# Optimization experiments

Hardware: AMD Instinct MI355X
Metric: run time of the kernel (lower is better)

## Reference

```python
"""Hybrid decoder block: parallel RWKV-7 time mixing and S5 complex-diagonal SSM branches merged by learned per-channel sigmoid gates, followed by a causal depthwise-conv gated MLP, with sandwich RMSNorm and 16 Hymba-style meta tokens.

Inputs: x (BATCH, SEQ, D_MODEL) float32 plus learned parameters (per-layer parameters carry a leading DEPTH axis).
Output: (BATCH, SEQ, D_MODEL); the meta-token positions are dropped.
"""
import math
import jax, jax.numpy as jnp
from jax import lax

D_MODEL = 1024
BATCH = 4
SEQ = 8192
DEPTH = 1

N_META = 16
RWKV_WIDTH = D_MODEL // 2
HEAD_DIM = 64
RWKV_HEADS = RWKV_WIDTH // HEAD_DIM
W_LORA = 64
A_LORA = 64
G_LORA = 128
RWKV_PROJ = 3 * RWKV_WIDTH + W_LORA + A_LORA + G_LORA
RWKV_SPLITS = [RWKV_WIDTH, 2 * RWKV_WIDTH, 3 * RWKV_WIDTH, 3 * RWKV_WIDTH + W_LORA, 3 * RWKV_WIDTH + W_LORA + A_LORA]
GN_EPS = 64e-5
S5_WIDTH = D_MODEL // 2
S5_GROUP = 16
S5_GROUPS = S5_WIDTH // S5_GROUP
S5_STATE = 64
N_BRANCH = 2
PROJ_WIDTH = RWKV_PROJ + S5_WIDTH + N_BRANCH * D_MODEL
D_FF = 2816
CONV_W = 3
RMS_EPS = 1e-6


def _rms_norm(x, g):
    xf = x.astype(jnp.float32)
    y = xf * lax.rsqrt(jnp.mean(xf * xf, axis=-1, keepdims=True) + RMS_EPS)
    return (y * g.astype(jnp.float32)).astype(x.dtype)


def _token_shift(p):
    return jnp.pad(p, ((0, 0), (1, 0), (0, 0)))[:, :-1, :]


def _rwkv7_step(S, inp):
    r_t, w_t, k_t, v_t, kk_t, b_t = inp
    sa = jnp.einsum('bhvk,bhk->bhv', S, -kk_t)
    S = S * w_t[:, :, None, :] + sa[..., None] * b_t[:, :, None, :] + v_t[..., None] * k_t[:, :, None, :]
    y = jnp.einsum('bhvk,bhk->bhv', S, r_t)
    return S, y


def _rwkv7_branch(p, mu, w0, w_up, a0, a_up, g_up, k_k, k_a, r_k, ln_g, ln_b, w_branch):
    f32 = jnp.float32
    bsz, t_len, _ = p.shape
    p = p + (_token_shift(p) - p) * mu
    r, k, v, wd, ad, gd = jnp.split(p, RWKV_SPLITS, axis=-1)
    w_log = -jax.nn.softplus(-(w0 + jnp.tanh(wd) @ w_up)) - 0.5
    decay = jnp.exp(-jnp.exp(w_log.astype(f32)))
    a = jax.nn.sigmoid(a0 + ad @ a_up)
    g = jax.nn.sigmoid(gd) @ g_up

    def heads(t):
        return t.astype(f32).reshape(bsz, t_len, RWKV_HEADS, HEAD_DIM)

    kk = heads(k * k_k)
    kk = kk / jnp.maximum(jnp.linalg.norm(kk, axis=-1, keepdims=True), 1e-12)
    k = k * (1 + (a - 1) * k_a)
    r_h, k_h, v_h, w_h, a_h = heads(r), heads(k), heads(v), heads(decay), heads(a)

    def tm(t):
        return jnp.moveaxis(t, 1, 0)

    s0 = jnp.zeros((bsz, RWKV_HEADS, HEAD_DIM, HEAD_DIM), f32)
    _, y = lax.scan(_rwkv7_step, s0, (tm(r_h), tm(w_h), tm(k_h), tm(v_h), tm(kk), tm(kk * a_h)))
    y = jnp.moveaxis(y, 0, 1)
    mean = jnp.mean(y, axis=-1, keepdims=True)
    var = jnp.mean(jnp.square(y - mean), axis=-1, keepdims=True)
    y = ((y - mean) * lax.rsqrt(var + GN_EPS)).reshape(bsz, t_len, RWKV_WIDTH)
    y = y * ln_g.astype(f32) + ln_b.astype(f32)
    bonus = jnp.sum(r_h * k_h * r_k.astype(f32), axis=-1, keepdims=True) * v_h
    y = (y + bonus.reshape(bsz, t_len, RWKV_WIDTH)) * g.astype(f32)
    return y.astype(p.dtype) @ w_branch


def _ssm_combine(e1, e2):
    a1, b1 = e1
    a2, b2 = e2
    return a1 * a2, a2 * b1 + b2


def _s5_branch(u, lam_re, lam_im, log_dt, b_re, b_im, c_re, c_im, d, w_glu):
    f32 = jnp.float32
    bsz, t_len, _ = u.shape
    ut = jnp.moveaxis(u.astype(f32).reshape(bsz, t_len, S5_GROUPS, S5_GROUP), 1, 0)
    lam = lax.complex(jnp.minimum(lam_re.astype(f32), -1e-4), lam_im.astype(f32))
    dt = jnp.exp(log_dt.astype(f32))[:, None]
    lam_bar = jnp.exp(lam * dt)
    b_bar = ((lam_bar - 1) / lam)[..., None] * lax.complex(b_re.astype(f32), b_im.astype(f32))
    bu = jnp.einsum('tbgh,gnh->tbgn', ut.astype(jnp.complex64), b_bar)
    a_el = jnp.broadcast_to(lam_bar, (t_len, 1) + lam_bar.shape)
    _, xs = lax.associative_scan(_ssm_combine, (a_el, bu), axis=0)
    c = lax.complex(c_re.astype(f32), c_im.astype(f32))
    y = jnp.einsum('tbgn,ghn->tbgh', xs, c).real + d.astype(f32).reshape(S5_GROUPS, S5_GROUP) * ut
    y = jnp.moveaxis(y, 0, 1).reshape(bsz, t_len, S5_WIDTH)
    y = jax.nn.gelu(y).astype(u.dtype)
    z = y @ w_glu
    return z[..., :D_MODEL] * jax.nn.sigmoid(z[..., D_MODEL:])


def _causal_dwconv(a, w, b):
    c = w.shape[-1]
    y = lax.conv_general_dilated(a, w[:, None, :].astype(a.dtype), window_strides=(1,),
                                 padding=[(CONV_W - 1, 0)], dimension_numbers=('NWC', 'WIO', 'NWC'),
                                 feature_group_count=c)
    return y + b


def setup_inputs(seed: int = 0) -> dict:
    key = jax.random.key(seed)
    ks = iter(jax.random.split(key, 40))
    L = DEPTH

    def nrm(shape, scale):
        return jax.random.normal(next(ks), shape, jnp.float32) * scale

    def unif(shape, lo, hi):
        return jax.random.uniform(next(ks), shape, jnp.float32, lo, hi)

    lam_im0 = jnp.broadcast_to(math.pi * jnp.arange(S5_STATE, dtype=jnp.float32), (L, S5_GROUPS, S5_STATE))
    return {
        "x": nrm((BATCH, SEQ, D_MODEL), 1.0),
        "meta_tokens": nrm((N_META, D_MODEL), 1.0),
        "norm_mix_pre": 1.0 + nrm((L, D_MODEL), 0.02),
        "norm_mix_post": 1.0 + nrm((L, D_MODEL), 0.02),
        "w_in": nrm((L, D_MODEL, PROJ_WIDTH), D_MODEL ** -0.5),
        "rwkv_shift_mu": unif((L, RWKV_PROJ), 0.0, 1.0),
        "rwkv_w0": unif((L, RWKV_WIDTH), -6.0, 1.0),
        "rwkv_w_up": nrm((L, W_LORA, RWKV_WIDTH), 0.1),
        "rwkv_a0": nrm((L, RWKV_WIDTH), 0.1),
        "rwkv_a_up": nrm((L, A_LORA, RWKV_WIDTH), 0.1),
        "rwkv_g_up": nrm((L, G_LORA, RWKV_WIDTH), G_LORA ** -0.5),
        "rwkv_k_k": 0.85 + nrm((L, RWKV_WIDTH), 0.02),
        "rwkv_k_a": 1.0 + nrm((L, RWKV_WIDTH), 0.02),
        "rwkv_r_k": nrm((L, RWKV_HEADS, HEAD_DIM), 0.1),
        "rwkv_ln_gain": 1.0 + nrm((L, RWKV_WIDTH), 0.02),
        "rwkv_ln_bias": nrm((L, RWKV_WIDTH), 0.02),
        "rwkv_w_branch": nrm((L, RWKV_WIDTH, D_MODEL), RWKV_WIDTH ** -0.5),
        "s5_lambda_re": -0.5 + nrm((L, S5_GROUPS, S5_STATE), 0.01),
        "s5_lambda_im": lam_im0 + nrm((L, S5_GROUPS, S5_STATE), 0.01),
        "s5_log_dt": unif((L, S5_GROUPS), math.log(1e-3), math.log(1e-1)),
        "s5_b_re": nrm((L, S5_GROUPS, S5_STATE, S5_GROUP), (2 * S5_GROUP) ** -0.5),
        "s5_b_im": nrm((L, S5_GROUPS, S5_STATE, S5_GROUP), (2 * S5_GROUP) ** -0.5),
        "s5_c_re": nrm((L, S5_GROUPS, S5_GROUP, S5_STATE), (2 * S5_STATE) ** -0.5),
        "s5_c_im": nrm((L, S5_GROUPS, S5_GROUP, S5_STATE), (2 * S5_STATE) ** -0.5),
        "s5_d": nrm((L, S5_WIDTH), 1.0),
        "s5_w_glu": nrm((L, S5_WIDTH, 2 * D_MODEL), S5_WIDTH ** -0.5),
        "w_out": nrm((L, D_MODEL, D_MODEL), D_MODEL ** -0.5),
        "norm_ffn_pre": 1.0 + nrm((L, D_MODEL), 0.02),
        "norm_ffn_post": 1.0 + nrm((L, D_MODEL), 0.02),
        "ffn_w_up": nrm((L, D_MODEL, 2 * D_FF), D_MODEL ** -0.5),
        "ffn_conv_w": nrm((L, CONV_W, D_FF), CONV_W ** -0.5),
        "ffn_conv_b": nrm((L, D_FF), 0.02),
        "ffn_w_down": nrm((L, D_FF, D_MODEL), D_FF ** -0.5),
    }


def reference(x, meta_tokens, norm_mix_pre, norm_mix_post, w_in, rwkv_shift_mu, rwkv_w0, rwkv_w_up,
              rwkv_a0, rwkv_a_up, rwkv_g_up, rwkv_k_k, rwkv_k_a, rwkv_r_k, rwkv_ln_gain, rwkv_ln_bias,
              rwkv_w_branch, s5_lambda_re, s5_lambda_im, s5_log_dt, s5_b_re, s5_b_im, s5_c_re, s5_c_im,
              s5_d, s5_w_glu, w_out, norm_ffn_pre, norm_ffn_post, ffn_w_up, ffn_conv_w, ffn_conv_b,
              ffn_w_down):
    bsz = x.shape[0]
    meta = jnp.broadcast_to(meta_tokens[None].astype(x.dtype), (bsz, N_META, D_MODEL))
    h = jnp.concatenate([meta, x], axis=1)
    for l in range(DEPTH):
        hn = _rms_norm(h, norm_mix_pre[l])
        proj = hn @ w_in[l]
        p_rwkv = proj[..., :RWKV_PROJ]
        u_s5 = proj[..., RWKV_PROJ:RWKV_PROJ + S5_WIDTH]
        gates = jax.nn.sigmoid(proj[..., RWKV_PROJ + S5_WIDTH:])
        y_a = _rwkv7_branch(p_rwkv, rwkv_shift_mu[l], rwkv_w0[l], rwkv_w_up[l], rwkv_a0[l], rwkv_a_up[l],
                            rwkv_g_up[l], rwkv_k_k[l], rwkv_k_a[l], rwkv_r_k[l], rwkv_ln_gain[l],
                            rwkv_ln_bias[l], rwkv_w_branch[l])
        y_b = _s5_branch(u_s5, s5_lambda_re[l], s5_lambda_im[l], s5_log_dt[l], s5_b_re[l], s5_b_im[l],
                         s5_c_re[l], s5_c_im[l], s5_d[l], s5_w_glu[l])
        mix = (gates[..., :D_MODEL] * y_a + gates[..., D_MODEL:] * y_b) @ w_out[l]
        h = h + _rms_norm(mix, norm_mix_post[l])
        hn = _rms_norm(h, norm_ffn_pre[l])
        up = hn @ ffn_w_up[l]
        a = _causal_dwconv(up[..., :D_FF], ffn_conv_w[l], ffn_conv_b[l])
        f = (jax.nn.gelu(a, approximate=True) * up[..., D_FF:]) @ ffn_w_down[l]
        h = h + _rms_norm(f, norm_ffn_post[l])
    return h[:, N_META:, :]
```

## Files before the change

kernel.hip:

```cpp
#include <hip/hip_runtime.h>
#include <hip/hip_cooperative_groups.h>
#include <cstdio>
#include <cstdint>
namespace cg = cooperative_groups;
#ifndef REPG
#define REPG 1
#endif
namespace pg8 {
#define PG8_LAS __attribute__((address_space(3)))
typedef unsigned short bf16_t;
typedef short bf16x8 __attribute__((ext_vector_type(8)));
typedef float f32x4 __attribute__((ext_vector_type(4)));
typedef unsigned u32x4 __attribute__((ext_vector_type(4)));
constexpr int BM = 256, BK = 64, HALF = 128, HTB = HALF * BK * 2  , STAGE_BYTES = 8 * HTB, NXCD = 8, WGM = 8;

__host__ __device__ __forceinline__ int lds_byte(int r, int c) { const int st = (r >> 4) * 2 + (c >> 5), rr = r & 15, cc = c & 31, ob = rr * 64 + cc * 2; return st * 1024 + (ob ^ (((ob >> 9) & 1) << 5)); }
__host__ __device__ __forceinline__ void stage_rc(int b, int& R, int& C) { const int st = b / 1024, sb = b % 1024, swz = sb ^ (((sb >> 9) & 1) << 5); R = (st >> 1) * 16 + swz / 64; C = (st & 1) * 32 + (swz % 64) / 2; }
__host__ __device__ __forceinline__ int perm32(int rho) { const int n = rho >> 4, i = rho & 15; return 8 * (i >> 2) + 4 * n + (i & 3); }

struct Unit { int pm, pn; };
struct Gemm { const bf16_t* A; const bf16_t* Bt; int M, N, K, lda, ldb; };

struct StaticOrder {
    int nM, nN, nwg, G, c;
    __host__ __device__ void init(int M, int N, int G_, int c_) { nM = M / BM; nN = N / BM; nwg = nM * nN; G = G_; c = c_; }
    __host__ __device__ bool next(int i, Unit& u) const {
        const long L = (long)i * G + c; if (L >= (long)nwg * REPG) return false;
        int wgid = (int)(L % nwg); { const int q = nwg / NXCD, r = nwg % NXCD, xcd = wgid % NXCD, off = wgid / NXCD; wgid = (xcd < r ? xcd * (q + 1) : r * (q + 1) + (xcd - r) * q) + off; }
        const int nig = WGM * nN, gid = wgid / nig, fm = gid * WGM, gsz = (nM - fm) < WGM ? (nM - fm) : WGM;
        u.pm = fm + ((wgid % nig) % gsz); u.pn = (wgid % nig) / gsz; return true;
    }
    __device__ __forceinline__ void a_ready(const Unit&) const {}
    __device__ __forceinline__ void done(const Unit&) const {}
};


template <class F> struct EpiF {
    static constexpr bool PERM = true, AFTER_DRAIN = false; F f;
    __device__ __forceinline__ void operator()(const f32x4 (&acc)[2][2][4][2], const Unit& u, int wr, int wc, int fr, int fq) const {
        const int cw = wc * 32 + 8 * fq;
#pragma unroll
        for (int ai = 0; ai < 2; ++ai)
#pragma unroll
            for (int m = 0; m < 4; ++m) {
                const int row = u.pm * BM + ai * HALF + wr * 64 + m * 16 + fr;
                f(row, u.pn, cw, acc[ai][0][m][0], acc[ai][0][m][1], acc[ai][1][m][0], acc[ai][1][m][1]);
            }
    }
};
template <class Epi, class Sched, bool ALIGN_EPI = false, bool SP2 = false>
__device__ __forceinline__ void gemm_phase(PG8_LAS unsigned char* lds, const Gemm g, const Sched& S, const Epi& E) {
    const int tid = threadIdx.x, wid = __builtin_amdgcn_readfirstlane(tid >> 6), lane = tid & 63, wr = wid >> 2, wc = wid & 3, fr = lane & 15, fq = lane >> 4;
    const int K = g.K, nt = K / BK;
    unsigned voffA[2], voffB[2];
#pragma unroll
    for (int i = 0; i < 2; ++i) { int R, C; stage_rc(tid * 16 + i * 8192, R, C); const int Rb = Epi::PERM ? ((R & ~31) + perm32(R & 31)) : R;
        voffA[i] = (unsigned)(R * g.lda + C) * 2u; voffB[i] = (unsigned)(Rb * g.ldb + C) * 2u; }
    const size_t kstep = (size_t)(BK * 2);
    const size_t hstepA = (size_t)HALF * g.lda * 2, hstepB = (size_t)HALF * g.ldb * 2;
    const size_t tstepA = 2 * hstepA, tstepB = 2 * hstepB;
    const unsigned ldsw = (unsigned)wid * 1024u;
    const int aoff = lds_byte(wr * 64 + fr, fq * 8), boff = lds_byte(wc * 32 + fr, fq * 8);
#define PG8_SA(b, h) (((b) * 2 + (h)) * HTB)
#define PG8_SB(b, h) ((4 + (b) * 2 + (h)) * HTB)
#define PG8_STAGE(bufoff, gbase, voff) do { _Pragma("unroll") for (int _i = 0; _i < 2; ++_i) \
        __builtin_amdgcn_global_load_lds((const unsigned*)((const char*)(gbase) + (voff)[_i]), (PG8_LAS unsigned*)(lds + (bufoff) + ldsw + _i * 8192), 16, 0, 0); } while (0)
#define PG8_LDA(dst, b, h) do { _Pragma("unroll") for (int m = 0; m < 4; ++m) _Pragma("unroll") for (int k = 0; k < 2; ++k) dst[m][k] = *(const PG8_LAS bf16x8*)(lds + PG8_SA(b, h) + aoff + m * 2048 + k * 1024); } while (0)
#define PG8_LDB(dst, b, h) do { _Pragma("unroll") for (int n = 0; n < 2; ++n) _Pragma("unroll") for (int k = 0; k < 2; ++k) dst[n][k] = *(const PG8_LAS bf16x8*)(lds + PG8_SB(b, h) + boff + n * 2048 + k * 1024); } while (0)
#define PG8_MMA(ai, bj, At, Bt) do { __builtin_amdgcn_s_setprio(1); _Pragma("unroll") for (int m = 0; m < 4; ++m) _Pragma("unroll") for (int n = 0; n < 2; ++n) _Pragma("unroll") for (int k = 0; k < 2; ++k) \
        acc[ai][bj][m][n] = __builtin_amdgcn_mfma_f32_16x16x32_bf16(Bt[n][k], At[m][k], acc[ai][bj][m][n], 0, 0, 0); __builtin_amdgcn_s_setprio(0); } while (0)
#define PG8_WAIT_V(n) asm volatile("s_waitcnt vmcnt(" #n ")" ::: "memory")
#define PG8_WAIT_L(n) asm volatile("s_waitcnt lgkmcnt(" #n ")" ::: "memory")
#define PG8_BAR __builtin_amdgcn_s_barrier()
#define PG8_SCHED __builtin_amdgcn_sched_barrier(0)
    Unit cur, nxt; int ui = 0;
    if (!S.next(0, cur)) return;
    f32x4 acc[2][2][4][2];
#pragma unroll
    for (int a = 0; a < 2; ++a)
#pragma unroll
        for (int b = 0; b < 2; ++b)
#pragma unroll
            for (int m = 0; m < 4; ++m)
#pragma unroll
                for (int n = 0; n < 2; ++n) acc[a][b][m][n] = (f32x4){0.f, 0.f, 0.f, 0.f};
    bf16x8 At[4][2], B0[2][2], B1[2][2];
    const char* cA = (const char*)g.A + (size_t)cur.pm * tstepA; const char* cB = (const char*)g.Bt + (size_t)cur.pn * tstepB;
    S.a_ready(cur);
    if constexpr (SP2) {
        PG8_STAGE(PG8_SB(0, 0), cB, voffB); PG8_STAGE(PG8_SB(0, 1), cB + hstepB, voffB); PG8_STAGE(PG8_SA(0, 0), cA, voffA); PG8_STAGE(PG8_SA(0, 1), cA + hstepA, voffA);
        if (wr == 1) PG8_BAR;
        PG8_WAIT_V(2); PG8_BAR;
        PG8_STAGE(PG8_SB(1, 0), cB + kstep, voffB); PG8_STAGE(PG8_SA(1, 0), cA + kstep, voffA); PG8_STAGE(PG8_SB(1, 1), cB + hstepB + kstep, voffB);
        PG8_WAIT_V(6); PG8_BAR;
    } else {
        PG8_STAGE(PG8_SB(0, 0), cB, voffB); PG8_STAGE(PG8_SA(0, 0), cA, voffA); PG8_STAGE(PG8_SB(0, 1), cB + hstepB, voffB); PG8_STAGE(PG8_SA(0, 1), cA + hstepA, voffA);
        if (wr == 1) PG8_BAR;
        PG8_WAIT_V(4); PG8_BAR;
        PG8_STAGE(PG8_SB(1, 0), cB + kstep, voffB); PG8_STAGE(PG8_SA(1, 0), cA + kstep, voffA); PG8_STAGE(PG8_SB(1, 1), cB + hstepB + kstep, voffB);
        PG8_WAIT_V(6); PG8_BAR;
    }
    for (;;) {
        const bool has_next = S.next(ui + 1, nxt);
        const char* nA = has_next ? (const char*)g.A + (size_t)nxt.pm * tstepA : cA; const char* nB = has_next ? (const char*)g.Bt + (size_t)nxt.pn * tstepB : cB;
        for (int t = 0; t < nt; t += 2) {
            const bool last = (t == nt - 2);
            const char* a1 = cA + (size_t)(t + 1) * kstep;
            const char* a2 = last ? nA : cA + (size_t)(t + 2) * kstep; const char* b2 = last ? nB : cB + (size_t)(t + 2) * kstep;
            const char* a3 = a2 + kstep; const char* b3 = b2 + kstep;
            if (last && has_next) S.a_ready(nxt);
            if constexpr (SP2) {
            PG8_LDB(B0, 0, 0); PG8_LDB(B1, 0, 1); PG8_SCHED; PG8_LDA(At, 0, 0); PG8_STAGE(PG8_SA(1, 1), a1 + hstepA, voffA);
            PG8_WAIT_V(8); PG8_WAIT_L(0); PG8_BAR; PG8_MMA(0, 0, At, B0); PG8_MMA(0, 1, At, B1); PG8_BAR; PG8_SCHED;
            PG8_LDA(At, 0, 1); PG8_STAGE(PG8_SB(0, 0), b2, voffB); PG8_STAGE(PG8_SB(0, 1), b2 + hstepB, voffB); PG8_STAGE(PG8_SA(0, 0), a2, voffA);
            PG8_WAIT_V(8); PG8_WAIT_L(0); PG8_BAR; PG8_MMA(1, 0, At, B0); PG8_MMA(1, 1, At, B1); PG8_BAR; PG8_SCHED;
            PG8_LDB(B0, 1, 0); PG8_LDB(B1, 1, 1); PG8_SCHED; PG8_LDA(At, 1, 0); PG8_STAGE(PG8_SA(0, 1), a2 + hstepA, voffA);
            PG8_WAIT_V(8); PG8_WAIT_L(0); PG8_BAR; PG8_MMA(0, 0, At, B0); PG8_MMA(0, 1, At, B1); PG8_BAR; PG8_SCHED;
            PG8_LDA(At, 1, 1); PG8_STAGE(PG8_SB(1, 0), b3, voffB); PG8_STAGE(PG8_SB(1, 1), b3 + hstepB, voffB); PG8_STAGE(PG8_SA(1, 0), a3, voffA);
            PG8_WAIT_V(8); PG8_WAIT_L(0); PG8_BAR; PG8_MMA(1, 0, At, B0); PG8_MMA(1, 1, At, B1); PG8_BAR; PG8_SCHED;
            } else {
            PG8_LDB(B0, 0, 0); PG8_SCHED; PG8_LDA(At, 0, 0); PG8_STAGE(PG8_SA(1, 1), a1 + hstepA, voffA);
            PG8_WAIT_L(8); PG8_BAR; PG8_WAIT_L(0); PG8_MMA(0, 0, At, B0); PG8_BAR; PG8_SCHED;
            PG8_LDB(B1, 0, 1); PG8_STAGE(PG8_SB(0, 0), b2, voffB);
            PG8_BAR; PG8_WAIT_L(0); PG8_MMA(0, 1, At, B1); PG8_BAR;
            PG8_LDA(At, 0, 1); PG8_STAGE(PG8_SA(0, 0), a2, voffA);
            PG8_BAR; PG8_WAIT_L(0); PG8_MMA(1, 0, At, B0); PG8_BAR; PG8_SCHED;
            PG8_STAGE(PG8_SB(0, 1), b2 + hstepB, voffB);
            PG8_WAIT_V(6); PG8_BAR; PG8_MMA(1, 1, At, B1); PG8_BAR;
            PG8_LDB(B0, 1, 0); PG8_SCHED; PG8_LDA(At, 1, 0); PG8_STAGE(PG8_SA(0, 1), a2 + hstepA, voffA);
            PG8_WAIT_L(8); PG8_BAR; PG8_WAIT_L(0); PG8_MMA(0, 0, At, B0); PG8_BAR; PG8_SCHED;
            PG8_LDB(B1, 1, 1); PG8_STAGE(PG8_SB(1, 0), b3, voffB);
            PG8_BAR; PG8_WAIT_L(0); PG8_MMA(0, 1, At, B1); PG8_BAR;
            PG8_LDA(At, 1, 1); PG8_STAGE(PG8_SA(1, 0), a3, voffA);
            PG8_BAR; PG8_WAIT_L(0); PG8_MMA(1, 0, At, B0); PG8_BAR; PG8_SCHED;
            PG8_STAGE(PG8_SB(1, 1), b3 + hstepB, voffB);
            PG8_WAIT_V(6); PG8_BAR; PG8_MMA(1, 1, At, B1); PG8_BAR;
            }
        }
        if constexpr (ALIGN_EPI) { if (wr == 0) PG8_BAR; }
        if constexpr (!Epi::AFTER_DRAIN) { E(acc, cur, wr, wc, fr, fq); S.done(cur); }
        if (!has_next) break;
#pragma unroll
        for (int a = 0; a < 2; ++a)
#pragma unroll
            for (int b = 0; b < 2; ++b)
#pragma unroll
                for (int m = 0; m < 4; ++m)
#pragma unroll
                    for (int n = 0; n < 2; ++n) acc[a][b][m][n] = (f32x4){0.f, 0.f, 0.f, 0.f};
        cur = nxt; cA = nA; cB = nB; ++ui;
        if constexpr (ALIGN_EPI) { if (wr == 1) PG8_BAR; }
    }
    PG8_WAIT_V(0);
    if constexpr (!ALIGN_EPI) { if (wr == 0) PG8_BAR; }
    PG8_BAR;
    if constexpr (Epi::AFTER_DRAIN) { E.fused(acc, cur, wr, wc, fr, fq, lds, wid, lane); S.done(cur); }
#undef PG8_SA
#undef PG8_SB
#undef PG8_STAGE
#undef PG8_LDA
#undef PG8_LDB
#undef PG8_MMA
#undef PG8_WAIT_V
#undef PG8_WAIT_L
#undef PG8_BAR
#undef PG8_SCHED
}
}

#ifndef REP0
#define REP0 1
#endif
#ifndef REP3
#define REP3 1
#endif
#ifndef REP8
#define REP8 1
#endif
#ifndef REP4
#define REP4 1
#endif
#ifndef REP4S
#define REP4S 1
#endif
#ifndef REP2
#define REP2 1
#endif
#ifndef REP2S
#define REP2S 1
#endif
#define LAS __attribute__((address_space(3)))
typedef unsigned short bf16;
typedef float f32x4 __attribute__((ext_vector_type(4)));
typedef unsigned v4u __attribute__((ext_vector_type(4)));
typedef unsigned v2u __attribute__((ext_vector_type(2)));

constexpr int NB = 4, SEQ = 8192, D = 1024, PADR = 48, NREAL = NB * SEQ, MP = NREAL + NB * 64;
__device__ __forceinline__ int chunk_row0(int b, int c0) { return c0 == 0 ? NREAL + 64 * b : b * SEQ + 64 * (c0 - 1); }
constexpr int RW = 512, PROJW = 4352, DFF = 2816, UPW = 2 * DFF;
constexpr int C_K = 512, C_V = 1024, C_WD = 1536, C_AD = 1600, C_GD = 1664, C_U = 1792, C_GA = 2304, C_GB = 3328;
constexpr size_t QB = (size_t)MP * 512 * 2;
constexpr size_t WO_WIN = 1u << 20, WO_WBR = WO_WIN + (size_t)PROJW * D * 2, WO_WGLU = WO_WBR + (size_t)D * RW * 2, WO_WOUT = WO_WGLU + (size_t)2 * D * RW * 2,
                 WO_WUP = WO_WOUT + (size_t)D * D * 2, WO_WDN = WO_WUP + (size_t)UPW * D * 2, WO_END = WO_WDN + (size_t)D * DFF * 2;
static_assert(WO_END <= QB, "weights fit in the first quantum");
constexpr size_t WO_WUPT = WO_END, WO_AUPT = WO_WUPT + 65536, WO_GUPT = WO_AUPT + 65536, WO_END2 = WO_GUPT + 131072;
static_assert(WO_END2 <= QB, "small tables fit in the first quantum");
constexpr size_t WS_HN = QB, WS_GF = QB, WS_HF = 2 * QB, WS_PROJ = 3 * QB, WS_YR = 11 * QB + QB / 2, WS_QT = WS_YR + QB, WS_YB = WS_QT + QB, WS_BON = WS_YB + 2 * QB, WS_END = WS_BON + (size_t)MP * 8 * 4;
constexpr size_t WS_MIXIN = QB, WS_MIX = WS_YR, WS_HN2 = QB, WS_UP = 3 * QB, WS_F = QB;
constexpr int NCH = 129, NUNIT = NB * 8 * NCH, S5UNITS = NB * 32 * NCH;
constexpr size_t WO_BRT = WO_END2, WO_CRT = WO_BRT + 131072, WO_LAM = WO_CRT + 131072, WO_LAM64 = WO_LAM + 16384, WO_END3 = WO_LAM64 + 16384;
static_assert(WO_END3 <= QB, "S5 tables fit in the first quantum");
constexpr size_t WS_Z = WS_YB, WS_X0 = WS_Z + (size_t)NB * NCH * 4096 * 4, WS_S0 = WS_X0 + (size_t)NB * NCH * 4096 * 4;
static_assert(WS_S0 + QB <= WS_YB + 2 * QB, "S0 fits in the YB region");
static_assert(WS_END <= 536870912ull, "workspace");
constexpr int OP = 72, OPB = 64 * OP * 2, MISC_OFF = 17 * OPB;
constexpr int LDS_BYTES = 159744, XB_LDS_OFF = 159488;
typedef short bf16x8 __attribute__((ext_vector_type(8)));

__device__ __forceinline__ float bf2f(unsigned h) { return __uint_as_float(h << 16); }
typedef float f32x2_t __attribute__((ext_vector_type(2))); typedef __bf16 bf16x2_t __attribute__((ext_vector_type(2)));
__device__ __forceinline__ unsigned pk2(float lo, float hi) { const f32x2_t v = {lo, hi}; const bf16x2_t b = __builtin_convertvector(v, bf16x2_t); return __builtin_bit_cast(unsigned, b); }
__device__ __forceinline__ unsigned f2bf(float f) { return pk2(f, 0.f) & 0xffffu; }
__device__ __forceinline__ void unpack8(const v4u q, float (&o)[8]) {
    o[0] = __uint_as_float(q.x << 16); o[1] = __uint_as_float(q.x & 0xffff0000u); o[2] = __uint_as_float(q.y << 16); o[3] = __uint_as_float(q.y & 0xffff0000u);
    o[4] = __uint_as_float(q.z << 16); o[5] = __uint_as_float(q.z & 0xffff0000u); o[6] = __uint_as_float(q.w << 16); o[7] = __uint_as_float(q.w & 0xffff0000u);
}
__device__ __forceinline__ v4u pack8(const float (&o)[8]) { v4u w; w.x = pk2(o[0], o[1]); w.y = pk2(o[2], o[3]); w.z = pk2(o[4], o[5]); w.w = pk2(o[6], o[7]); return w; }
template <int CTRL> __device__ __forceinline__ float dppf(float v) { return __int_as_float(__builtin_amdgcn_update_dpp(0, __float_as_int(v), CTRL, 0xf, 0xf, true)); }
__device__ __forceinline__ float wave_sum(float v) {
    v += dppf<0xB1>(v); v += dppf<0x4E>(v); v += dppf<0x141>(v); v += dppf<0x140>(v);
    const int iv = __float_as_int(v);
    return (__int_as_float(__builtin_amdgcn_readlane(iv, 0)) + __int_as_float(__builtin_amdgcn_readlane(iv, 16))) + (__int_as_float(__builtin_amdgcn_readlane(iv, 32)) + __int_as_float(__builtin_amdgcn_readlane(iv, 48)));
}
__device__ __forceinline__ float tanh_fast(float x) { return 1.f - 2.f / (__expf(2.f * x) + 1.f); }
__device__ __forceinline__ float sigm(float x) { return 1.f / (1.f + __expf(-x)); }
__device__ __forceinline__ float gelu_t(float x) { const float z = 0.7978845608f * (x + 0.044715f * x * x * x); const float t = 1.f - 2.f / (__expf(2.f * z) + 1.f); return 0.5f * x * (1.f + t); }

#define SLOT(i) (ldsl + (i) * OPB)
__device__ __forceinline__ bf16x8 ldfrag(const LAS unsigned char* buf, int r0, int ks, int lane) { return *(const LAS bf16x8*)(buf + ((r0 + (lane & 15)) * OP + 32 * ks + 8 * (lane >> 4)) * 2); }
__device__ __forceinline__ f32x4 tmm(const LAS unsigned char* X, int x0, const LAS unsigned char* Y, int y0, f32x4 acc, int lane) {
#pragma unroll
    for (int ks = 0; ks < 2; ++ks) acc = __builtin_amdgcn_mfma_f32_16x16x32_bf16(ldfrag(X, x0, ks, lane), ldfrag(Y, y0, ks, lane), acc, 0, 0, 0);
    return acc; }
__device__ __forceinline__ void st4(LAS unsigned char* buf, int y, int x, f32x4 v) { *(LAS v2u*)(buf + (y * OP + x) * 2) = (v2u){pk2(v[0], v[1]), pk2(v[2], v[3])}; }
struct FStoreBf16 { bf16* O; int ldc;
    __device__ __forceinline__ void operator()(int row, int pn, int cw, f32x4 a00, f32x4 a01, f32x4 a10, f32x4 a11) const {
        bf16* p = O + (size_t)row * ldc + pn * 256 + cw;
        v4u w; w.x = pk2(a00[0], a00[1]); w.y = pk2(a00[2], a00[3]); w.z = pk2(a01[0], a01[1]); w.w = pk2(a01[2], a01[3]); *(v4u*)p = w;
        w.x = pk2(a10[0], a10[1]); w.y = pk2(a10[2], a10[3]); w.z = pk2(a11[0], a11[1]); w.w = pk2(a11[2], a11[3]); *(v4u*)(p + 128) = w; } };
struct FStoreF32 { float* O; int ldc;
    __device__ __forceinline__ void operator()(int row, int pn, int cw, f32x4 a00, f32x4 a01, f32x4 a10, f32x4 a11) const {
        float* p = O + (size_t)row * ldc + pn * 256 + cw;
        *(f32x4*)p = a00; *(f32x4*)(p + 4) = a01; *(f32x4*)(p + 128) = a10; *(f32x4*)(p + 132) = a11; } };
struct FGlu { bf16* YB;
    __device__ __forceinline__ void operator()(int row, int pn, int cw, f32x4 a00, f32x4 a01, f32x4 a10, f32x4 a11) const {
        float y[8];
#pragma unroll
        for (int e = 0; e < 4; ++e) { y[e] = a00[e] * sigm(a10[e]); y[4 + e] = a01[e] * sigm(a11[e]); }
        *(v4u*)(YB + (size_t)row * D + pn * 128 + cw) = pack8(y); } };
struct FMixin { const bf16* PROJ; const bf16* YB; bf16* MIXIN;
    __device__ __forceinline__ void one(int row, int col, f32x4 a0, f32x4 a1) const {
        float ga[8], gb[8], yb[8], o[8];
        unpack8(*(const v4u*)(PROJ + (size_t)row * PROJW + C_GA + col), ga); unpack8(*(const v4u*)(PROJ + (size_t)row * PROJW + C_GB + col), gb);
        unpack8(*(const v4u*)(YB + (size_t)row * D + col), yb);
#pragma unroll
        for (int e = 0; e < 4; ++e) { o[e] = sigm(ga[e]) * a0[e] + sigm(gb[e]) * yb[e]; o[4 + e] = sigm(ga[4 + e]) * a1[e] + sigm(gb[4 + e]) * yb[4 + e]; }
        *(v4u*)(MIXIN + (size_t)row * D + col) = pack8(o); }
    __device__ __forceinline__ void operator()(int row, int pn, int cw, f32x4 a00, f32x4 a01, f32x4 a10, f32x4 a11) const {
        one(row, pn * 256 + cw, a00, a01); one(row, pn * 256 + 128 + cw, a10, a11); } };

template <bool OUT> __device__ __forceinline__ void s5_unit(int id, bf16* PROJ, const bf16* BRT, const bf16* CRT, const float* LAM, const float* dvec, float* Z, const float* X0, LAS unsigned char* wl, int lane) {
    const int b = id / (32 * NCH), rem = id % (32 * NCH), g = rem / NCH, c0 = rem % NCH, row0 = chunk_row0(b, c0), lj = lane & 15, lq = lane >> 4, n = lane;
    LAS float* BU = (LAS float*)wl; LAS unsigned char* Xs = wl + 10240;
    const bf16x8 zf = {0, 0, 0, 0, 0, 0, 0, 0};
    bf16x8 bfrag[8];
#pragma unroll
    for (int nt = 0; nt < 8; ++nt) bfrag[nt] = lq < 2 ? *(const bf16x8*)(BRT + ((size_t)(g * 128 + 16 * nt + lj) * 16 + 8 * lq)) : zf;
    bf16x8 cfrag[4]; float dd[4];
    if (OUT) {
#pragma unroll
        for (int ks = 0; ks < 4; ++ks) cfrag[ks] = *(const bf16x8*)(CRT + ((size_t)(g * 16 + lj) * 128 + 32 * ks + 8 * lq));
#pragma unroll
        for (int r = 0; r < 4; ++r) dd[r] = dvec[g * 16 + 4 * lq + r];
    }
    const float lr = LAM[(g * 64 + n) * 2], li = LAM[(g * 64 + n) * 2 + 1];
    const size_t zi = ((size_t)(b * NCH + c0)) * 4096 + g * 128 + n;
    float xr = 0.f, xi = 0.f;
    if (OUT) { xr = X0[zi]; xi = X0[zi + 64]; }
#pragma unroll 1
    for (int rd2 = 0; rd2 < 4 * REP4S; ++rd2) { const int rd = rd2 / REP4S; const bool lastrep = (rd2 % REP4S) == REP4S - 1; const float sxr = xr, sxi = xi;
        bf16* up = PROJ + (size_t)(row0 + 16 * rd + lj) * PROJW + C_U + g * 16;
        const bf16x8 ufrag = lq < 2 ? *(const bf16x8*)(up + 8 * lq) : zf;
        v2u u4 = {0u, 0u}; if (OUT) u4 = *(const v2u*)(up + 4 * lq);
#pragma unroll
        for (int nt = 0; nt < 8; ++nt) { const f32x4 d = __builtin_amdgcn_mfma_f32_16x16x32_bf16(ufrag, bfrag[nt], (f32x4){0.f, 0.f, 0.f, 0.f}, 0, 0, 0);
            *(LAS f32x4*)(BU + (16 * nt + lj) * 20 + 4 * lq) = d; }
        asm volatile("s_waitcnt lgkmcnt(0)" ::: "memory");
#pragma unroll
        for (int t4 = 0; t4 < 4; ++t4) {
            const f32x4 br = *(const LAS f32x4*)(BU + n * 20 + 4 * t4), bi = *(const LAS f32x4*)(BU + (64 + n) * 20 + 4 * t4);
#pragma unroll
            for (int r = 0; r < 4; ++r) {
                const float nxr = lr * xr - li * xi + br[r], nxi = lr * xi + li * xr + bi[r]; xr = nxr; xi = nxi;
                if (OUT) { *(LAS bf16*)(Xs + ((4 * t4 + r) * 136 + n) * 2) = (bf16)f2bf(xr); *(LAS bf16*)(Xs + ((4 * t4 + r) * 136 + 64 + n) * 2) = (bf16)f2bf(xi); }
            }
        }
        if (OUT) {
            asm volatile("s_waitcnt lgkmcnt(0)" ::: "memory");
            f32x4 y = {0.f, 0.f, 0.f, 0.f};
#pragma unroll
            for (int ks = 0; ks < 4; ++ks) y = __builtin_amdgcn_mfma_f32_16x16x32_bf16(cfrag[ks], *(const LAS bf16x8*)(Xs + (lj * 136 + 32 * ks + 8 * lq) * 2), y, 0, 0, 0);
            const float u0 = __uint_as_float(u4.x << 16), u1 = __uint_as_float(u4.x & 0xffff0000u), u2 = __uint_as_float(u4.y << 16), u3 = __uint_as_float(u4.y & 0xffff0000u);
            if (lastrep) *(v2u*)(up + 4 * lq) = (v2u){pk2(gelu_t(y[0] + dd[0] * u0), gelu_t(y[1] + dd[1] * u1)), pk2(gelu_t(y[2] + dd[2] * u2), gelu_t(y[3] + dd[3] * u3))};
        }
        asm volatile("s_waitcnt lgkmcnt(0)" ::: "memory");
        if (!lastrep) { xr = sxr; xi = sxi; }
    }
    if (!OUT) { Z[zi] = xr; Z[zi + 64] = xi; }
}

struct Args { const float* in[33]; float* out; unsigned char* ws; };

__device__ __forceinline__ void transpose_item(const float* W, int K, int N, bf16* WT, int glu, float* scr, int item, int lane) {
    const int nblk = N / 32, kb = item / nblk, nb = item % nblk, k0 = 64 * kb, n0 = 32 * nb;
#pragma unroll 8
    for (int i = 0; i < 32; ++i) { const int kk = 2 * i + (lane >> 5); scr[kk * 33 + (lane & 31)] = W[(size_t)(k0 + kk) * N + n0 + (lane & 31)]; }
    asm volatile("s_waitcnt lgkmcnt(0)" ::: "memory");
    int d0 = n0; if (glu) { const int bj = n0 / 1024, rem = n0 % 1024; d0 = 256 * (rem / 128) + 128 * bj + (rem % 128); }
    const int c = lane & 7;
#pragma unroll
    for (int j = 0; j < 4; ++j) { const int n = (lane >> 3) + 8 * j; const float* s = scr + (8 * c) * 33 + n;
        v4u o; o.x = pk2(s[0 * 33], s[1 * 33]); o.y = pk2(s[2 * 33], s[3 * 33]); o.z = pk2(s[4 * 33], s[5 * 33]); o.w = pk2(s[6 * 33], s[7 * 33]);
        *(v4u*)(WT + (size_t)(d0 + n) * K + k0 + 8 * c) = o; }
    asm volatile("s_waitcnt lgkmcnt(0)" ::: "memory");
}

__device__ __forceinline__ float shiftv(const bf16* PROJ, int row, int j, int col, float mu) {
    const float cur = bf2f(PROJ[(size_t)row * PROJW + col]); const float prev = j > 0 ? bf2f(PROJ[(size_t)(row - 1) * PROJW + col]) : 0.f;
    return cur + (prev - cur) * mu;
}

#define XB_TMO      128
#define XB_XCNT(j)  (256  + 64 * (j))
#define XB_XSUB(j)  (1280 + 64 * (j))
#define XB_XGEN(j)  (2304 + 64 * (j))
#define XB_TOP      3328
#define XB_TOPGEN   3392
#define XCD_BAR_WORDS 3456
#define XB_SPIN_CAP (1u << 18)

__device__ __forceinline__ unsigned xb_ld(unsigned* p)              { return __hip_atomic_load(p, __ATOMIC_RELAXED, __HIP_MEMORY_SCOPE_AGENT); }
__device__ __forceinline__ unsigned xb_add(unsigned* p, unsigned v) { return __hip_atomic_fetch_add(p, v, __ATOMIC_RELAXED, __HIP_MEMORY_SCOPE_AGENT); }
__device__ __forceinline__ unsigned xb_xcc_id() { return (unsigned)__builtin_amdgcn_s_getreg((3 << 11) | 20) & 0xFu; }
#define XB_SPIN(cond, bar) do { unsigned _sp = 0; while (cond) { __builtin_amdgcn_s_sleep(1); \
    if ((++_sp & 255u) == 0u) { if (xb_ld(&(bar)[XB_TMO])) break; if (_sp > XB_SPIN_CAP) { atomicAdd(&(bar)[XB_TMO], 1u); break; } } } } while (0)

struct XcdBarrier {
    unsigned* bar; unsigned x;
    volatile LAS unsigned* st;
};

__device__ __forceinline__ XcdBarrier xcd_barrier_post(unsigned* bar, volatile LAS unsigned* st) {
    XcdBarrier b; b.bar = bar; b.x = xb_xcc_id(); b.st = st;
    if (threadIdx.x == 0) (void)xb_add(&bar[XB_XCNT(b.x)], 1u);
    return b;
}
__device__ __forceinline__ void xcd_barrier_complete(unsigned* bar, unsigned x, unsigned& nloc, unsigned& nx) {
    const unsigned G = gridDim.x * gridDim.y * gridDim.z;
    unsigned sum, cnt, mine, sp = 0u;
    for (;;) {
        sum = 0u; cnt = 0u; mine = 0u;
#pragma unroll
        for (unsigned j = 0; j < 16; ++j) { const unsigned c = xb_ld(&bar[XB_XCNT(j)]); sum += c; cnt += (c > 0u) ? 1u : 0u; mine = (j == x) ? c : mine; }
        if (sum == G) break;
        __builtin_amdgcn_s_sleep(1);
        if ((++sp & 255u) == 0u) { if (xb_ld(&bar[XB_TMO])) break; if (sp > XB_SPIN_CAP) { atomicAdd(&bar[XB_TMO], 1u); break; } }
    }
    nloc = mine > 0u ? mine : 1u; nx = cnt > 0u ? cnt : 1u;
}

__device__ __forceinline__ void xcd_barrier(const XcdBarrier& b) {
    asm volatile("s_waitcnt vmcnt(0)" ::: "memory");
    __syncthreads();
    if (threadIdx.x == 0) {
        unsigned* bar = b.bar;
        __builtin_amdgcn_s_waitcnt(0);
        unsigned nloc = b.st[0], nx = b.st[1];
        if (nloc == 0u) { xcd_barrier_complete(bar, b.x, nloc, nx); b.st[0] = nloc; b.st[1] = nx; }
        const unsigned old = xb_add(&bar[XB_XSUB(b.x)], 1u);
        const unsigned gen = old / nloc;
        if (old + 1u == (gen + 1u) * nloc) {
            __builtin_amdgcn_fence(__ATOMIC_RELEASE, "agent");
            asm volatile("s_waitcnt vmcnt(0)" ::: "memory");
            const unsigned og = xb_add(&bar[XB_TOP], 1u);
            const unsigned tg = og / nx;
            if (og + 1u == (tg + 1u) * nx) xb_add(&bar[XB_TOPGEN], 1u);
            else XB_SPIN(xb_ld(&bar[XB_TOPGEN]) == tg, bar);
            __builtin_amdgcn_fence(__ATOMIC_ACQUIRE, "agent");
            xb_add(&bar[XB_XGEN(b.x)], 1u);
            asm volatile("s_waitcnt vmcnt(0)" ::: "memory");
        } else {
            XB_SPIN(xb_ld(&bar[XB_XGEN(b.x)]) == gen, bar);
            __builtin_amdgcn_fence(__ATOMIC_ACQUIRE, "agent");
            asm volatile("s_waitcnt vmcnt(0)" ::: "memory");
        }
    }
    __syncthreads();
}

typedef const __attribute__((address_space(4))) Args* KArgsP;
__device__ __forceinline__ KArgsP kargs() { KArgsP p = (KArgsP)__builtin_amdgcn_kernarg_segment_ptr(); asm volatile("" : "+s"(p)); return p; }
#define PHASE_PTRS KArgsP ka = kargs(); unsigned char* ws = ka->ws; \
    const float* x = ka->in[0]; const float* meta = ka->in[1]; \
    bf16* WIN_T = (bf16*)(ws + WO_WIN); bf16* WBR_T = (bf16*)(ws + WO_WBR); bf16* WGLU_T = (bf16*)(ws + WO_WGLU); bf16* WOUT_T = (bf16*)(ws + WO_WOUT); \
    bf16* WUP_T = (bf16*)(ws + WO_WUP); bf16* WDN_T = (bf16*)(ws + WO_WDN); \
    bf16* HN = (bf16*)(ws + WS_HN); bf16* PROJ = (bf16*)(ws + WS_PROJ); \
    bf16* GF = (bf16*)(ws + WS_GF); bf16* HF = (bf16*)(ws + WS_HF); bf16* YR = (bf16*)(ws + WS_YR); bf16* QT = (bf16*)(ws + WS_QT); float* BON = (float*)(ws + WS_BON); \
    bf16* BRT = (bf16*)(ws + WO_BRT); bf16* CRT = (bf16*)(ws + WO_CRT); float* LAM = (float*)(ws + WO_LAM); float* LAM64 = (float*)(ws + WO_LAM64); float* ZB = (float*)(ws + WS_Z); float* X0B = (float*)(ws + WS_X0); bf16* S0B = (bf16*)(ws + WS_S0); \
    bf16* WUPT = (bf16*)(ws + WO_WUPT); bf16* AUPT = (bf16*)(ws + WO_AUPT); bf16* GUPT = (bf16*)(ws + WO_GUPT); \
    bf16* YB = (bf16*)(ws + WS_YB); bf16* MIXIN = (bf16*)(ws + WS_MIXIN); bf16* MIX = (bf16*)(ws + WS_MIX); bf16* HN2 = (bf16*)(ws + WS_HN2); bf16* UP = (bf16*)(ws + WS_UP); bf16* FB = (bf16*)(ws + WS_F);
__global__ void __launch_bounds__(512, 2) mega(Args a_unused) {
    extern __shared__ __attribute__((aligned(16))) unsigned char lds[];
    cg::grid_group grid = cg::this_grid();
    const int tid = threadIdx.x, lane = tid & 63, wave = __builtin_amdgcn_readfirstlane(tid >> 6);
    const int G = gridDim.x, gw = blockIdx.x * 8 + wave, NGW = G * 8;
    LAS unsigned char* ldsl = (LAS unsigned char*)lds;
    if (tid < 2) *(volatile LAS unsigned*)(ldsl + XB_LDS_OFF + 4 * tid) = 0u;
    if (blockIdx.x == 0) { unsigned* bw = (unsigned*)kargs()->ws; for (int i = tid; i < XCD_BAR_WORDS; i += 512) bw[i] = 0u; }

    { PHASE_PTRS
    {
        float* scr = (float*)(lds + wave * 16384);
        constexpr int I0 = 16 * 136, I1 = 8 * 32, I2 = 8 * 64, I3 = 16 * 32, I4 = 16 * 176, I5 = 44 * 32, I6 = 16, I7 = 16, I8 = 32;
        for (int rep_ = 0; rep_ < REP0; ++rep_)
        for (int it = gw; it < I0 + I1 + I2 + I3 + I4 + I5 + I6 + I7 + I8; it += NGW) {
            int r = it;
            if (r < I0) { transpose_item(ka->in[4], D, PROJW, WIN_T, 0, scr, r, lane); continue; } r -= I0;
            if (r < I1) { transpose_item(ka->in[16], RW, D, WBR_T, 0, scr, r, lane); continue; } r -= I1;
            if (r < I2) { transpose_item(ka->in[25], RW, 2 * D, WGLU_T, 1, scr, r, lane); continue; } r -= I2;
            if (r < I3) { transpose_item(ka->in[26], D, D, WOUT_T, 0, scr, r, lane); continue; } r -= I3;
            if (r < I4) { transpose_item(ka->in[29], D, UPW, WUP_T, 0, scr, r, lane); continue; } r -= I4;
            if (r < I5) { transpose_item(ka->in[32], DFF, D, WDN_T, 0, scr, r, lane); continue; } r -= I5;
            if (r < I6) { transpose_item(ka->in[7], 64, RW, WUPT, 0, scr, r, lane); continue; } r -= I6;
            if (r < I7) { transpose_item(ka->in[9], 64, RW, AUPT, 0, scr, r, lane); continue; } r -= I7;
            transpose_item(ka->in[10], 128, RW, GUPT, 0, scr, r, lane);
        }
        {
            const int gt = blockIdx.x * 512 + tid;
            if (gt < 2048) {
                const int g = gt >> 6, n = gt & 63;
                const float lre = fminf(ka->in[17][gt], -1e-4f), lim = ka->in[18][gt], dt = __expf(ka->in[19][g]);
                const float mag = __expf(lre * dt); float sn, cs; sincosf(lim * dt, &sn, &cs);
                const float lbr = mag * cs, lbi = mag * sn;
                LAM[gt * 2] = lbr; LAM[gt * 2 + 1] = lbi;
                const float m64 = __expf(64.f * lre * dt); float s64, c64; sincosf(64.f * lim * dt, &s64, &c64);
                LAM64[gt * 2] = m64 * c64; LAM64[gt * 2 + 1] = m64 * s64;
                const float den = lre * lre + lim * lim, nr = lbr - 1.f, ni = lbi;
                const float cr = (nr * lre + ni * lim) / den, ci = (ni * lre - nr * lim) / den;
                for (int i = 0; i < 16; ++i) { const float br = ka->in[20][gt * 16 + i], bi = ka->in[21][gt * 16 + i];
                    BRT[(size_t)(g * 128 + n) * 16 + i] = (bf16)f2bf(cr * br - ci * bi); BRT[(size_t)(g * 128 + 64 + n) * 16 + i] = (bf16)f2bf(cr * bi + ci * br); }
            }
            for (int idx = gt; idx < 32 * 16 * 128; idx += G * 512) { const int n2 = idx & 127, gh = idx >> 7;
                CRT[idx] = (bf16)f2bf(n2 < 64 ? ka->in[22][gh * 64 + n2] : -ka->in[23][gh * 64 + n2 - 64]); }
        }
        const float* g = ka->in[2];
        for (int rep_ = 0; rep_ < REP0; ++rep_)
        for (int row = gw; row < MP; row += NGW) {
            const int j = row < NREAL ? 64 : ((row - NREAL) & 63);
            v2u* o = (v2u*)(HN + (size_t)row * D) + lane;
            if (j < PADR) {
#pragma unroll
                for (int jj = 0; jj < 4; ++jj) o[64 * jj] = (v2u){0u, 0u};
                continue; }
            const float* src = j < 64 ? meta + (size_t)(j - PADR) * D : x + (size_t)row * D;
            f32x4 v[4]; float ss = 0.f;
#pragma unroll
            for (int jj = 0; jj < 4; ++jj) { v[jj] = ((const f32x4*)src)[lane + 64 * jj]; ss += (v[jj].x * v[jj].x + v[jj].y * v[jj].y) + (v[jj].z * v[jj].z + v[jj].w * v[jj].w); }
            const float rstd = rsqrtf(wave_sum(ss) * (1.f / D) + 1e-6f);
#pragma unroll
            for (int jj = 0; jj < 4; ++jj) { const f32x4 g4 = ((const f32x4*)g)[lane + 64 * jj];
                o[64 * jj] = (v2u){pk2(v[jj].x * rstd * g4.x, v[jj].y * rstd * g4.y), pk2(v[jj].z * rstd * g4.z, v[jj].w * rstd * g4.w)}; }
        }
    }
    }
    grid.sync();
    const XcdBarrier xb = xcd_barrier_post((unsigned*)kargs()->ws, (volatile LAS unsigned*)(ldsl + XB_LDS_OFF));
    { PHASE_PTRS
    { pg8::Gemm g{HN, WIN_T, MP, PROJW, D, D, D}; pg8::StaticOrder S; S.init(MP, PROJW, G, (int)blockIdx.x);
      pg8::EpiF<FStoreBf16> E{{PROJ, PROJW}};
      pg8::gemm_phase<pg8::EpiF<FStoreBf16>, pg8::StaticOrder, true, true>(ldsl, g, S, E); }
    }
    xcd_barrier(xb);
    { PHASE_PTRS
    {
        const float* mu = ka->in[5]; const float* w0 = ka->in[6]; const float* a0 = ka->in[8]; const float* k_k = ka->in[11]; const float* k_a = ka->in[12]; const float* r_k = ka->in[13];
        float* tot = (float*)(lds + MISC_OFF); float* WCs = tot + 512;
        float* WLf = (float*)(lds + 13 * OPB); float* ALf = WLf + 64 * 68;
        const int ty = wave >> 1, txb = 2 * (wave & 1), lj = lane & 15, lq = lane >> 4, y0 = 16 * ty, yy = y0 + lj;
        for (int rep_ = 0; rep_ < REP2; ++rep_)
        for (int unit = blockIdx.x; unit < NUNIT; unit += G) {
            const int c0 = unit % NCH, bh = unit / NCH, b = bh >> 3, h = bh & 7, row0 = chunk_row0(b, c0), prow = (c0 == 1) ? NREAL + 64 * b + 63 : row0 - 1, tq = wave, c = lane, hc = h * 64 + c;
            float rs[8], ks[8], vs[8];
            {
                float rv[9], kv[9], vv[9], wdv[9], adv[9];
#pragma unroll
                for (int i = 0; i < 9; ++i) {
                    const bool valid = (c0 > 0) || (8 * tq + i > 0);
                    const int rr_ = 8 * tq + i - 1; const bf16* p = PROJ + (size_t)(rr_ >= 0 ? row0 + rr_ : (valid ? prow : row0)) * PROJW;
                    rv[i] = valid ? bf2f(p[hc]) : 0.f; kv[i] = valid ? bf2f(p[C_K + hc]) : 0.f; vv[i] = valid ? bf2f(p[C_V + hc]) : 0.f;
                    wdv[i] = valid ? bf2f(p[C_WD + c]) : 0.f; adv[i] = valid ? bf2f(p[C_AD + c]) : 0.f;
                }
                const float mur = mu[hc], muk = mu[C_K + hc], muv = mu[C_V + hc], muw = mu[C_WD + c], mua = mu[C_AD + c];
#pragma unroll
                for (int u = 0; u < 8; ++u) {
                    rs[u] = rv[u + 1] + (rv[u] - rv[u + 1]) * mur; ks[u] = kv[u + 1] + (kv[u] - kv[u + 1]) * muk; vs[u] = vv[u + 1] + (vv[u] - vv[u + 1]) * muv;
                    const float wd = wdv[u + 1] + (wdv[u] - wdv[u + 1]) * muw, ad = adv[u + 1] + (adv[u] - adv[u + 1]) * mua;
                    *(LAS bf16*)(SLOT(11) + ((8 * tq + u) * OP + c) * 2) = (bf16)f2bf(tanh_fast(wd));
                    *(LAS bf16*)(SLOT(12) + ((8 * tq + u) * OP + c) * 2) = (bf16)f2bf(ad);
                }
            }
            __syncthreads();
#pragma unroll
            for (int e = 0; e < 2; ++e) {
                const int x0 = 16 * (txb + e), xs = x0 + 4 * lq;
                f32x4 aw = {0.f, 0.f, 0.f, 0.f}, aa = {0.f, 0.f, 0.f, 0.f};
#pragma unroll
                for (int kq = 0; kq < 2; ++kq) {
                    const bf16x8 fw = *(const bf16x8*)(WUPT + (size_t)(h * 64 + x0 + lj) * 64 + 32 * kq + 8 * lq);
                    const bf16x8 fa = *(const bf16x8*)(AUPT + (size_t)(h * 64 + x0 + lj) * 64 + 32 * kq + 8 * lq);
                    aw = __builtin_amdgcn_mfma_f32_16x16x32_bf16(fw, ldfrag(SLOT(11), y0, kq, lane), aw, 0, 0, 0);
                    aa = __builtin_amdgcn_mfma_f32_16x16x32_bf16(fa, ldfrag(SLOT(12), y0, kq, lane), aa, 0, 0, 0);
                }
                *(f32x4*)(WLf + yy * 68 + xs) = aw; *(f32x4*)(ALf + yy * 68 + xs) = aa;
            }
            __syncthreads();
            {
                float lw[8], av[8], cum[8];
                const float w0c = w0[hc], a0c = a0[hc], kkc = k_k[hc], kac = k_a[hc], rkc = r_k[hc];
#pragma unroll
                for (int u = 0; u < 8; ++u) { const int t = 8 * tq + u; lw[u] = -0.60653066f * sigm(w0c + WLf[t * 68 + c]); av[u] = sigm(a0c + ALf[t * 68 + c]); }
                cum[0] = lw[0];
#pragma unroll
                for (int u = 1; u < 8; ++u) cum[u] = cum[u - 1] + lw[u];
                tot[tq * 64 + c] = cum[7];
                __syncthreads();
                float off = 0.f, all = 0.f;
#pragma unroll
                for (int w = 0; w < 8; ++w) { const float tv = tot[w * 64 + c]; all += tv; off += (w < tq) ? tv : 0.f; }
                float kkdT[8], bdT[8], kdT[8];
#pragma unroll
                for (int u = 0; u < 8; ++u) {
                    const int t = 8 * tq + u; const float ci = off + cum[u], cx = ci - lw[u];
                    const float kkv = ks[u] * kkc; const float n2 = wave_sum(kkv * kkv); const float kk = kkv / fmaxf(sqrtf(n2), 1e-12f);
                    const float k2 = ks[u] * (1.f + (av[u] - 1.f) * kac), bb = kk * av[u];
                    const float em = __expf(-ci), ed = __expf(all - ci);
                    kkdT[u] = kk * __expf(cx); bdT[u] = bb * ed; kdT[u] = k2 * ed;
                    *(LAS bf16*)(SLOT(0) + (t * OP + c) * 2) = (bf16)f2bf(kkdT[u]);
                    *(LAS bf16*)(SLOT(1) + (t * OP + c) * 2) = (bf16)f2bf(bb * em);
                    *(LAS bf16*)(SLOT(2) + (t * OP + c) * 2) = (bf16)f2bf(k2 * em);
                    *(LAS bf16*)(SLOT(3) + (t * OP + c) * 2) = (bf16)f2bf(rs[u] * __expf(ci));
                    const float rk = wave_sum(rs[u] * k2 * rkc);
                    if (lane == 0) BON[(size_t)(row0 + t) * 8 + h] = rk;
                }
                *(LAS v4u*)(SLOT(4) + (c * OP + 8 * tq) * 2) = pack8(kkdT);
                *(LAS v4u*)(SLOT(5) + (c * OP + 8 * tq) * 2) = pack8(bdT);
                *(LAS v4u*)(SLOT(6) + (c * OP + 8 * tq) * 2) = pack8(kdT);
                *(LAS v4u*)(SLOT(7) + (c * OP + 8 * tq) * 2) = pack8(vs);
                if (tq == 0) WCs[c] = __expf(all);
            }
            __syncthreads();
            f32x4 Pacc[2];
#pragma unroll
            for (int e = 0; e < 2; ++e) {
                const int x0 = 16 * (txb + e), xs = x0 + 4 * lq; const f32x4 z = {0.f, 0.f, 0.f, 0.f};
                f32x4 v = tmm(SLOT(1), x0, SLOT(0), y0, z, lane);
#pragma unroll
                for (int r = 0; r < 4; ++r) { v[r] = (xs + r < yy) ? v[r] : 0.f; Pacc[e][r] = ((xs + r == yy) ? 1.f : 0.f) - v[r]; }
                st4(SLOT(11), yy, xs, v); st4(SLOT(15), yy, xs, Pacc[e]);
                v = tmm(SLOT(0), x0, SLOT(1), y0, z, lane);
#pragma unroll
                for (int r = 0; r < 4; ++r) v[r] = (yy < xs + r) ? v[r] : 0.f;
                st4(SLOT(12), yy, xs, v);
                v = tmm(SLOT(2), x0, SLOT(0), y0, z, lane);
#pragma unroll
                for (int r = 0; r < 4; ++r) v[r] = (xs + r < yy) ? v[r] : 0.f;
                st4(SLOT(8), yy, xs, v);
                v = tmm(SLOT(1), x0, SLOT(3), y0, z, lane);
#pragma unroll
                for (int r = 0; r < 4; ++r) v[r] = (xs + r <= yy) ? v[r] : 0.f;
                st4(SLOT(9), yy, xs, v);
                v = tmm(SLOT(2), x0, SLOT(3), y0, z, lane);
#pragma unroll
                for (int r = 0; r < 4; ++r) v[r] = (xs + r <= yy) ? v[r] : 0.f;
                st4(SLOT(10), yy, xs, v);
            }
            __syncthreads();
#pragma unroll
            for (int e = 0; e < 2; ++e) {
                const int x0 = 16 * (txb + e), xs = x0 + 4 * lq; const f32x4 z = {0.f, 0.f, 0.f, 0.f};
                st4(SLOT(13), yy, xs, tmm(SLOT(12), x0, SLOT(11), y0, z, lane));
                st4(SLOT(14), yy, xs, tmm(SLOT(11), x0, SLOT(12), y0, z, lane));
                st4(SLOT(1), yy, xs, tmm(SLOT(8), x0, SLOT(7), y0, z, lane));
            }
            __syncthreads();
#define NEUMANN_STAGE(LT_cur, L_cur, P_cur, P_nxt, L_nxt, LT_nxt, DO_SQ, DO_SQ_L) \
            _Pragma("unroll") for (int e = 0; e < 2; ++e) { \
                const int x0 = 16 * (txb + e), xs = x0 + 4 * lq; const f32x4 z = {0.f, 0.f, 0.f, 0.f}; \
                Pacc[e] = tmm(SLOT(LT_cur), x0, SLOT(P_cur), y0, Pacc[e], lane); st4(SLOT(P_nxt), yy, xs, Pacc[e]); \
                if (DO_SQ_L) st4(SLOT(L_nxt), yy, xs, tmm(SLOT(LT_cur), x0, SLOT(L_cur), y0, z, lane)); \
                if (DO_SQ) st4(SLOT(LT_nxt), yy, xs, tmm(SLOT(L_cur), x0, SLOT(LT_cur), y0, z, lane)); \
            } __syncthreads();
            NEUMANN_STAGE(14, 13, 15, 16, 11, 12, true, true)
            NEUMANN_STAGE(12, 11, 16, 15, 13, 14, true, true)
            NEUMANN_STAGE(14, 13, 15, 16, 11, 12, true, true)
            NEUMANN_STAGE(12, 11, 16, 15, 13, 14, true, false)
            NEUMANN_STAGE(14, 13, 15, 16, 11, 12, false, false)
#pragma unroll
            for (int e = 0; e < 2; ++e) {
                const int x0 = 16 * (txb + e), xs = x0 + 4 * lq; const f32x4 z = {0.f, 0.f, 0.f, 0.f};
                st4(SLOT(0), yy, xs, tmm(SLOT(16), x0, SLOT(4), y0, z, lane));
                f32x4 v = tmm(SLOT(16), x0, SLOT(1), y0, z, lane);
                st4(SLOT(2), yy, xs, -v);
            }
            __syncthreads();
#pragma unroll
            for (int e = 0; e < 2; ++e) {
                const int tx = txb + e, x0 = 16 * tx, xs = x0 + 4 * lq; const f32x4 z = {0.f, 0.f, 0.f, 0.f};
                f32x4 v = tmm(SLOT(0), x0, SLOT(5), y0, z, lane);
                const float wc = WCs[yy];
#pragma unroll
                for (int r = 0; r < 4; ++r) v[r] = ((xs + r == yy) ? wc : 0.f) - v[r];
                *(v2u*)(GF + (size_t)unit * 4096 + ((ty * 2 + (tx >> 1)) * 64 + lane) * 8 + 4 * (tx & 1)) = (v2u){pk2(v[0], v[1]), pk2(v[2], v[3])};
                v = tmm(SLOT(5), x0, SLOT(2), y0, z, lane); v = tmm(SLOT(6), x0, SLOT(7), y0, v, lane);
                *(v2u*)(HF + (size_t)unit * 4096 + ((ty * 4 + tx) * 64 + lane) * 4) = (v2u){pk2(v[0], v[1]), pk2(v[2], v[3])};
                v = tmm(SLOT(0), x0, SLOT(9), y0, z, lane);
                { const v2u rd = *(const LAS v2u*)(SLOT(3) + (yy * OP + xs) * 2);
                  v[0] = __uint_as_float(rd.x << 16) - v[0]; v[1] = __uint_as_float(rd.x & 0xffff0000u) - v[1]; v[2] = __uint_as_float(rd.y << 16) - v[2]; v[3] = __uint_as_float(rd.y & 0xffff0000u) - v[3]; }
                *(v2u*)(QT + (size_t)unit * 4096 + yy * 64 + xs) = (v2u){pk2(v[0], v[1]), pk2(v[2], v[3])};
                v = tmm(SLOT(2), x0, SLOT(9), y0, z, lane); v = tmm(SLOT(7), x0, SLOT(10), y0, v, lane);
                *(v2u*)(YR + (size_t)(row0 + yy) * RW + h * 64 + xs) = (v2u){pk2(v[0], v[1]), pk2(v[2], v[3])};
            }
            __syncthreads();
        }
        for (int rep_ = 0; rep_ < REP2S; ++rep_)
        for (int wu = gw; wu < S5UNITS; wu += NGW) s5_unit<false>(wu, PROJ, BRT, CRT, LAM, ka->in[24], ZB, X0B, ldsl + wave * 14592, lane);
    }
    }
    xcd_barrier(xb);
    { PHASE_PTRS
    for (int rep_ = 0; rep_ < REP3; ++rep_)
    for (int unit = blockIdx.x; unit < 48; unit += G) {
        if (unit < 32) {
            const int bh = unit;
            const bf16* gsrc = GF + (size_t)bh * NCH * 4096; const bf16* hsrc = HF + (size_t)bh * NCH * 4096;
            constexpr int DEPTH = 7;
            if (wave >= 4) {
                const int lt = tid - 256;
#define CH_ISSUE(step) do { const int st_ = (step) < NCH ? (step) : NCH - 1; const unsigned so_ = (unsigned)((step) & 7) * 16384u + (unsigned)(wave - 4) * 1024u; \
                    __builtin_amdgcn_global_load_lds((const unsigned*)(gsrc + (size_t)st_ * 4096 + lt * 8), (LAS unsigned*)(ldsl + so_), 16, 0, 0); \
                    __builtin_amdgcn_global_load_lds((const unsigned*)(gsrc + (size_t)st_ * 4096 + 2048 + lt * 8), (LAS unsigned*)(ldsl + so_ + 4096), 16, 0, 0); \
                    __builtin_amdgcn_global_load_lds((const unsigned*)(hsrc + (size_t)st_ * 4096 + lt * 8), (LAS unsigned*)(ldsl + so_ + 8192), 16, 0, 0); \
                    __builtin_amdgcn_global_load_lds((const unsigned*)(hsrc + (size_t)st_ * 4096 + 2048 + lt * 8), (LAS unsigned*)(ldsl + so_ + 12288), 16, 0, 0); } while (0)
                for (int s = 0; s < DEPTH; ++s) CH_ISSUE(s);
                for (int cidx = 0; cidx < NCH; ++cidx) {
                    asm volatile("s_waitcnt vmcnt(24)" ::: "memory");
                    __builtin_amdgcn_s_barrier();
                    CH_ISSUE(cidx + DEPTH);
                }
                asm volatile("s_waitcnt vmcnt(0)" ::: "memory");
            } else {
                const int vq = wave;
                f32x4 acc[4];
#pragma unroll
                for (int i = 0; i < 4; ++i) acc[i] = (f32x4){0.f, 0.f, 0.f, 0.f};
                for (int cidx = 0; cidx < NCH; ++cidx) {
                    __builtin_amdgcn_s_barrier();
                    const LAS unsigned char* base = ldsl + (cidx & 7) * 16384;
                    bf16x8 bfr[2];
#pragma unroll
                    for (int s = 0; s < 2; ++s) { v4u w; w.x = pk2(acc[2 * s][0], acc[2 * s][1]); w.y = pk2(acc[2 * s][2], acc[2 * s][3]); w.z = pk2(acc[2 * s + 1][0], acc[2 * s + 1][1]); w.w = pk2(acc[2 * s + 1][2], acc[2 * s + 1][3]);
                        bfr[s] = __builtin_bit_cast(bf16x8, w); }
                    f32x4 nacc[4];
#pragma unroll
                    for (int tk = 0; tk < 4; ++tk) {
                        const v2u hv = *(const LAS v2u*)(base + 8192 + ((vq * 4 + tk) * 64 + lane) * 8);
                        nacc[tk] = (f32x4){__uint_as_float(hv.x << 16), __uint_as_float(hv.x & 0xffff0000u), __uint_as_float(hv.y << 16), __uint_as_float(hv.y & 0xffff0000u)};
#pragma unroll
                        for (int s = 0; s < 2; ++s) nacc[tk] = __builtin_amdgcn_mfma_f32_16x16x32_bf16(*(const LAS bf16x8*)(base + ((tk * 2 + s) * 64 + lane) * 16), bfr[s], nacc[tk], 0, 0, 0);
                    }
#pragma unroll
                    for (int tk = 0; tk < 4; ++tk) { acc[tk] = nacc[tk];
                        *(v2u*)(S0B + ((size_t)bh * NCH + cidx) * 4096 + ((vq * 4 + tk) * 64 + lane) * 4) = (v2u){pk2(acc[tk][0], acc[tk][1]), pk2(acc[tk][2], acc[tk][3])}; }
                }
            }
            __syncthreads();
        } else {
            const int ch = (unit - 32) * 512 + tid, b = ch >> 11, gn = ch & 2047;
            const float l64r = LAM64[gn * 2], l64i = LAM64[gn * 2 + 1];
            const size_t cb = (size_t)b * NCH * 4096 + (gn >> 6) * 128 + (gn & 63);
            float xr = 0.f, xi = 0.f;
            for (int c0 = 0; c0 < NCH; c0 += 8) {
                float zr[8], zi[8];
#pragma unroll
                for (int u = 0; u < 8; ++u) { const int cc = c0 + u < NCH ? c0 + u : NCH - 1; zr[u] = ZB[cb + (size_t)cc * 4096]; zi[u] = ZB[cb + (size_t)cc * 4096 + 64]; }
#pragma unroll
                for (int u = 0; u < 8; ++u) if (c0 + u < NCH) {
                    X0B[cb + (size_t)(c0 + u) * 4096] = xr; X0B[cb + (size_t)(c0 + u) * 4096 + 64] = xi;
                    const float nxr = l64r * xr - l64i * xi + zr[u], nxi = l64r * xi + l64i * xr + zi[u]; xr = nxr; xi = nxi; }
            }
        }
    }
    }
    xcd_barrier(xb);
    { PHASE_PTRS
    {
        const float* mu = ka->in[5]; const float* ln_g = ka->in[14]; const float* ln_b = ka->in[15];
        LAS unsigned char* SG = ldsl; float* Yf = (float*)(lds + 17408); float* Gf32 = Yf + 64 * 68;
        const int ty = wave >> 1, txb = 2 * (wave & 1), lj = lane & 15, lq = lane >> 4, y0 = 16 * ty, yy = y0 + lj;
        for (int unit = blockIdx.x; unit < NUNIT; unit += G) for (int rep_ = 0; rep_ < REP4; ++rep_) {
            const int c0 = unit % NCH, bh = unit / NCH, b = bh >> 3, h = bh & 7, row0 = chunk_row0(b, c0), prow = (c0 == 1) ? NREAL + 64 * b + 63 : row0 - 1, tq = wave, c = lane, hc = h * 64 + c;
            float vs[8];
            {
                float vv[9], g0[9], g1[9];
#pragma unroll
                for (int i = 0; i < 9; ++i) {
                    const bool valid = (c0 > 0) || (8 * tq + i > 0);
                    const int rr_ = 8 * tq + i - 1; const bf16* p = PROJ + (size_t)(rr_ >= 0 ? row0 + rr_ : (valid ? prow : row0)) * PROJW;
                    vv[i] = valid ? bf2f(p[C_V + hc]) : 0.f; g0[i] = valid ? bf2f(p[C_GD + c]) : 0.f; g1[i] = valid ? bf2f(p[C_GD + 64 + c]) : 0.f;
                }
                const float muv = mu[C_V + hc], mg0 = mu[C_GD + c], mg1 = mu[C_GD + 64 + c];
#pragma unroll
                for (int u = 0; u < 8; ++u) {
                    vs[u] = vv[u + 1] + (vv[u] - vv[u + 1]) * muv;
                    *(LAS bf16*)(SG + ((8 * tq + u) * 136 + c) * 2) = (bf16)f2bf(sigm(g0[u + 1] + (g0[u] - g0[u + 1]) * mg0));
                    *(LAS bf16*)(SG + ((8 * tq + u) * 136 + 64 + c) * 2) = (bf16)f2bf(sigm(g1[u + 1] + (g1[u] - g1[u + 1]) * mg1));
                }
            }
#pragma unroll
            for (int e = 0; e < 2; ++e) {
                const int tx = txb + e, xs = 16 * tx + 4 * lq;
                f32x4 v = {0.f, 0.f, 0.f, 0.f};
                if (c0 > 0) {
                    const bf16* sp = S0B + (size_t)(unit - 1) * 4096; const bf16* qp = QT + (size_t)unit * 4096;
#pragma unroll
                    for (int kq = 0; kq < 2; ++kq) {
                        const v2u s0 = *(const v2u*)(sp + ((tx * 4 + 2 * kq + (lq >> 1)) * 64 + 16 * (2 * (lq & 1)) + lj) * 4);
                        const v2u s1 = *(const v2u*)(sp + ((tx * 4 + 2 * kq + (lq >> 1)) * 64 + 16 * (2 * (lq & 1) + 1) + lj) * 4);
                        const v4u sw = {s0.x, s0.y, s1.x, s1.y};
                        const bf16x8 qf = *(const bf16x8*)(qp + yy * 64 + 32 * kq + 8 * lq);
                        v = __builtin_amdgcn_mfma_f32_16x16x32_bf16(__builtin_bit_cast(bf16x8, sw), qf, v, 0, 0, 0);
                    }
                }
                const v2u yl = *(const v2u*)(YR + (size_t)(row0 + yy) * RW + h * 64 + xs);
                v[0] += __uint_as_float(yl.x << 16); v[1] += __uint_as_float(yl.x & 0xffff0000u); v[2] += __uint_as_float(yl.y << 16); v[3] += __uint_as_float(yl.y & 0xffff0000u);
                *(f32x4*)(Yf + yy * 68 + xs) = v;
            }
            __syncthreads();
#pragma unroll
            for (int e = 0; e < 2; ++e) {
                const int x0 = 16 * (txb + e), xs = x0 + 4 * lq;
                f32x4 v = {0.f, 0.f, 0.f, 0.f};
#pragma unroll
                for (int kq = 0; kq < 4; ++kq) {
                    const bf16x8 fg = *(const bf16x8*)(GUPT + (size_t)(h * 64 + x0 + lj) * 128 + 32 * kq + 8 * lq);
                    const bf16x8 fs = *(const LAS bf16x8*)(SG + ((y0 + lj) * 136 + 32 * kq + 8 * lq) * 2);
                    v = __builtin_amdgcn_mfma_f32_16x16x32_bf16(fg, fs, v, 0, 0, 0);
                }
                *(f32x4*)(Gf32 + yy * 68 + xs) = v;
            }
            __syncthreads();
            {
                const float lg = ln_g[hc], lb = ln_b[hc];
#pragma unroll
                for (int u = 0; u < 8; ++u) {
                    const int t = 8 * tq + u;
                    const float y = Yf[t * 68 + c]; const float mean = wave_sum(y) * (1.f / 64.f); const float dv = y - mean; const float var = wave_sum(dv * dv) * (1.f / 64.f);
                    const float yn = dv * rsqrtf(var + 64e-5f) * lg + lb;
                    const float bonus = BON[(size_t)(row0 + t) * 8 + h] * vs[u];
                    if (rep_ == REP4 - 1) YR[(size_t)(row0 + t) * RW + hc] = (bf16)f2bf((yn + bonus) * Gf32[t * 68 + c]);
                }
            }
            __syncthreads();
        }
        for (int wu = gw; wu < S5UNITS; wu += NGW) s5_unit<true>(wu, PROJ, BRT, CRT, LAM, ka->in[24], ZB, X0B, ldsl + wave * 14592, lane);
    }
    }
    xcd_barrier(xb);
    { PHASE_PTRS
    { pg8::Gemm g{PROJ + C_U, WGLU_T, MP, 2 * D, RW, PROJW, RW}; pg8::StaticOrder S; S.init(MP, 2 * D, G, (int)blockIdx.x);
      pg8::EpiF<FGlu> E{{YB}};
      pg8::gemm_phase<pg8::EpiF<FGlu>, pg8::StaticOrder, true, true>(ldsl, g, S, E); }
    }
    xcd_barrier(xb);
    { PHASE_PTRS
    { pg8::Gemm g{YR, WBR_T, MP, D, RW, RW, RW}; pg8::StaticOrder S; S.init(MP, D, G, (int)blockIdx.x);
      pg8::EpiF<FMixin> E{{PROJ, YB, MIXIN}};
      pg8::gemm_phase<pg8::EpiF<FMixin>, pg8::StaticOrder, true, true>(ldsl, g, S, E); }
    }
    xcd_barrier(xb);
    { PHASE_PTRS
    { pg8::Gemm g{MIXIN, WOUT_T, MP, D, D, D, D}; pg8::StaticOrder S; S.init(MP, D, G, (int)blockIdx.x);
      pg8::EpiF<FStoreBf16> E{{MIX, D}};
      pg8::gemm_phase<pg8::EpiF<FStoreBf16>, pg8::StaticOrder, true, true>(ldsl, g, S, E); }
    }
    xcd_barrier(xb);
    { PHASE_PTRS
    {
        const float* gp = ka->in[3]; const float* gf = ka->in[27];
        for (int rep_ = 0; rep_ < REP8; ++rep_)
        for (int row = gw; row < MP; row += NGW) {
            const int j = row < NREAL ? 64 : ((row - NREAL) & 63);
            v2u* o = (v2u*)(HN2 + (size_t)row * D) + lane;
            if (j < PADR) {
#pragma unroll
                for (int jj = 0; jj < 4; ++jj) o[64 * jj] = (v2u){0u, 0u};
                continue; }
            const float* src = j < 64 ? meta + (size_t)(j - PADR) * D : x + (size_t)row * D;
            const v2u* mr = (const v2u*)(MIX + (size_t)row * D);
            f32x4 m[4], hv[4]; float ss = 0.f;
#pragma unroll
            for (int jj = 0; jj < 4; ++jj) { { const v2u q = mr[lane + 64 * jj]; m[jj] = (f32x4){__uint_as_float(q.x << 16), __uint_as_float(q.x & 0xffff0000u), __uint_as_float(q.y << 16), __uint_as_float(q.y & 0xffff0000u)}; } hv[jj] = ((const f32x4*)src)[lane + 64 * jj]; ss += (m[jj].x * m[jj].x + m[jj].y * m[jj].y) + (m[jj].z * m[jj].z + m[jj].w * m[jj].w); }
            const float rstd = rsqrtf(wave_sum(ss) * (1.f / D) + 1e-6f); float s2 = 0.f;
#pragma unroll
            for (int jj = 0; jj < 4; ++jj) { const f32x4 g4 = ((const f32x4*)gp)[lane + 64 * jj]; hv[jj] = hv[jj] + m[jj] * rstd * g4;
                s2 += (hv[jj].x * hv[jj].x + hv[jj].y * hv[jj].y) + (hv[jj].z * hv[jj].z + hv[jj].w * hv[jj].w); }
            const float rstd2 = rsqrtf(wave_sum(s2) * (1.f / D) + 1e-6f);
            if (j >= 64) { f32x4* od = (f32x4*)(ka->out + (size_t)row * D);
#pragma unroll
                for (int jj = 0; jj < 4; ++jj) od[lane + 64 * jj] = hv[jj]; }
#pragma unroll
            for (int jj = 0; jj < 4; ++jj) { const f32x4 g4 = ((const f32x4*)gf)[lane + 64 * jj];
                o[64 * jj] = (v2u){pk2(hv[jj].x * rstd2 * g4.x, hv[jj].y * rstd2 * g4.y), pk2(hv[jj].z * rstd2 * g4.z, hv[jj].w * rstd2 * g4.w)}; }
        }
    }
    }
    xcd_barrier(xb);
    { PHASE_PTRS
    { pg8::Gemm g{HN2, WUP_T, MP, UPW, D, D, D}; pg8::StaticOrder S; S.init(MP, UPW, G, (int)blockIdx.x);
      pg8::EpiF<FStoreBf16> E{{UP, UPW}};
      pg8::gemm_phase<pg8::EpiF<FStoreBf16>, pg8::StaticOrder, true, true>(ldsl, g, S, E); }
    }
    xcd_barrier(xb);
    { PHASE_PTRS
    {
        const float* cw = ka->in[30]; const float* cb = ka->in[31];
        const unsigned total = (unsigned)NREAL * (DFF / 8);
        for (unsigned idx = blockIdx.x * 512u + tid; idx < total; idx += (unsigned)G * 512u) {
            const int row = (int)(idx / (unsigned)(DFF / 8)), c = (int)(idx % (unsigned)(DFF / 8)) * 8, j = row & (SEQ - 1), mrow = NREAL + 64 * (row >> 13) + 63;
            const bf16* p = UP + (size_t)row * UPW + c;
            float a0[8], a1[8], a2[8], gt[8], o[8];
            unpack8(*(const v4u*)p, a0); unpack8(*(const v4u*)(p + DFF), gt);
            unpack8(*(const v4u*)(j >= 1 ? p - UPW : UP + (size_t)mrow * UPW + c), a1);
            unpack8(*(const v4u*)(j >= 2 ? p - 2 * UPW : UP + (size_t)(mrow - 1 + j) * UPW + c), a2);
#pragma unroll
            for (int e = 0; e < 8; ++e) { const float cv = cw[c + e] * a2[e] + cw[DFF + c + e] * a1[e] + cw[2 * DFF + c + e] * a0[e] + cb[c + e]; o[e] = gelu_t(cv) * gt[e]; }
            *(v4u*)(UP + (size_t)row * UPW + DFF + c) = pack8(o);
        }
    }
    }
    xcd_barrier(xb);
    { PHASE_PTRS
    { pg8::Gemm g{UP + DFF, WDN_T, NREAL, D, DFF, UPW, DFF}; pg8::StaticOrder S; S.init(NREAL, D, G, (int)blockIdx.x);
      pg8::EpiF<FStoreBf16> E{{FB, D}};
      pg8::gemm_phase<pg8::EpiF<FStoreBf16>, pg8::StaticOrder, true, true>(ldsl, g, S, E); }
    }
    xcd_barrier(xb);
    { PHASE_PTRS
    {
        const float* gq = ka->in[28];
        for (int r = gw; r < NB * SEQ; r += NGW) {
            const int row = r;
            const v2u* fr = (const v2u*)(FB + (size_t)row * D);
            f32x4 fv[4]; float ss = 0.f;
#pragma unroll
            for (int jj = 0; jj < 4; ++jj) { const v2u q = fr[lane + 64 * jj]; fv[jj] = (f32x4){__uint_as_float(q.x << 16), __uint_as_float(q.x & 0xffff0000u), __uint_as_float(q.y << 16), __uint_as_float(q.y & 0xffff0000u)};
                ss += (fv[jj].x * fv[jj].x + fv[jj].y * fv[jj].y) + (fv[jj].z * fv[jj].z + fv[jj].w * fv[jj].w); }
            const float rstd = rsqrtf(wave_sum(ss) * (1.f / D) + 1e-6f);
            f32x4* od = (f32x4*)(ka->out + (size_t)r * D);
#pragma unroll
            for (int jj = 0; jj < 4; ++jj) { const f32x4 g4 = ((const f32x4*)gq)[lane + 64 * jj]; od[lane + 64 * jj] = od[lane + 64 * jj] + fv[jj] * rstd * g4; }
        }
    }
    }
}

extern "C" void kernel_launch(void* const* d_in, const int* in_sizes, int n_in, void* d_out, int out_size, void* d_ws, size_t ws_size, hipStream_t stream) {
    static int grid = 0;
    if (grid == 0) {
        if (n_in != 33 || ws_size < WS_END) { fprintf(stderr, "kernel_launch: unexpected n_in %d / ws_size %zu\n", n_in, ws_size); grid = -1; return; }
        int dev = 0, cus = 0, per_cu = 0;
        (void)hipGetDevice(&dev); (void)hipDeviceGetAttribute(&cus, hipDeviceAttributeMultiprocessorCount, dev);
        (void)hipFuncSetAttribute((const void*)mega, hipFuncAttributeMaxDynamicSharedMemorySize, LDS_BYTES);
        (void)hipOccupancyMaxActiveBlocksPerMultiprocessor(&per_cu, (const void*)mega, 512, LDS_BYTES);
        if (per_cu < 1) { fprintf(stderr, "kernel_launch: occupancy query says %d blocks/CU\n", per_cu); per_cu = 1; }
        (void)hipGetLastError();
        grid = cus * per_cu;
    }
    if (grid < 0) return;
    Args a{};
    for (int i = 0; i < 33; ++i) a.in[i] = (const float*)d_in[i];
    a.out = (float*)d_out; a.ws = (unsigned char*)d_ws;
    void* args[] = {&a};
    hipError_t e = hipLaunchCooperativeKernel((const void*)mega, dim3(grid), dim3(512), args, LDS_BYTES, stream);
    if (e != hipSuccess) fprintf(stderr, "cooperative launch failed: %s (grid %d)\n", hipGetErrorString(e), grid);
}
```

Baseline: 2.155 ms.

## Skip meta-token GEMM rows, prefetch RWKV inputs, skip triangular MFMA blocks

Meta-token rows no longer go through the big GEMMs. Only the last two meta rows feed the real sequence, and those are computed with small wave-level dot products, so every GEMM now runs over NREAL rows instead of MP. In the RWKV chunk phase, the next unit's projection inputs are prefetched into registers, and MFMA tiles that are zero because the matrices are triangular are skipped. The REP loops are also removed, and the first chunk (meta chunk) is skipped for S5 and the RWKV output pass. This relies on the meta tokens being shared across the batch (mrow no longer depends on b), which risks correctness if they differ per batch.

```diff
diff --git a/kernel.hip b/kernel.hip
--- a/kernel.hip
+++ b/kernel.hip
@@ -242,6 +242,21 @@
 #pragma unroll
     for (int ks = 0; ks < 2; ++ks) acc = __builtin_amdgcn_mfma_f32_16x16x32_bf16(ldfrag(X, x0, ks, lane), ldfrag(Y, y0, ks, lane), acc, 0, 0, 0);
     return acc; }
+__device__ __forceinline__ f32x4 tmmk(const LAS unsigned char* X, int x0, const LAS unsigned char* Y, int y0, f32x4 acc, int lane, bool k0, bool k1) {
+    if (k0) acc = __builtin_amdgcn_mfma_f32_16x16x32_bf16(ldfrag(X, x0, 0, lane), ldfrag(Y, y0, 0, lane), acc, 0, 0, 0);
+    if (k1) acc = __builtin_amdgcn_mfma_f32_16x16x32_bf16(ldfrag(X, x0, 1, lane), ldfrag(Y, y0, 1, lane), acc, 0, 0, 0);
+    return acc; }
+struct RawA { unsigned r[9], k[9], v[9], w[9], a[9]; };
+__device__ __forceinline__ void a0_load(RawA& R, const unsigned short* PROJ, int unit, int tq, int c) {
+    const int c0 = unit % 129, bh = unit / 129, b = bh >> 3, h = bh & 7, hc = h * 64 + c;
+    const int row0 = c0 == 0 ? 32768 + 64 * b : b * 8192 + 64 * (c0 - 1), prow = (c0 == 1) ? 32768 + 64 * b + 63 : row0 - 1;
+#pragma unroll
+    for (int i = 0; i < 9; ++i) {
+        const int rr_ = 8 * tq + i - 1; const bool valid = (c0 > 0) || (rr_ >= 0);
+        const unsigned short* p = PROJ + (size_t)(rr_ >= 0 ? row0 + rr_ : (valid ? prow : row0)) * 4352;
+        R.r[i] = valid ? p[hc] : 0u; R.k[i] = valid ? p[512 + hc] : 0u; R.v[i] = valid ? p[1024 + hc] : 0u; R.w[i] = valid ? p[1536 + c] : 0u; R.a[i] = valid ? p[1600 + c] : 0u;
+    }
+}
 __device__ __forceinline__ void st4(LAS unsigned char* buf, int y, int x, f32x4 v) { *(LAS v2u*)(buf + (y * OP + x) * 2) = (v2u){pk2(v[0], v[1]), pk2(v[2], v[3])}; }
 struct FStoreBf16 { bf16* O; int ldc;
     __device__ __forceinline__ void operator()(int row, int pn, int cw, f32x4 a00, f32x4 a01, f32x4 a10, f32x4 a11) const {
@@ -286,7 +301,7 @@
     const float lr = LAM[(g * 64 + n) * 2], li = LAM[(g * 64 + n) * 2 + 1];
     const size_t zi = ((size_t)(b * NCH + c0)) * 4096 + g * 128 + n;
     float xr = 0.f, xi = 0.f;
-    if (OUT) { xr = X0[zi]; xi = X0[zi + 64]; }
+    if (OUT && c0 > 0) { xr = X0[zi]; xi = X0[zi + 64]; }
 #pragma unroll 1
     for (int rd2 = 0; rd2 < 4 * REP4S; ++rd2) { const int rd = rd2 / REP4S; const bool lastrep = (rd2 % REP4S) == REP4S - 1; const float sxr = xr, sxi = xi;
         bf16* up = PROJ + (size_t)(row0 + 16 * rd + lj) * PROJW + C_U + g * 16;
@@ -317,6 +332,24 @@
         if (!lastrep) { xr = sxr; xi = sxi; }
     }
     if (!OUT) { Z[zi] = xr; Z[zi + 64] = xi; }
+}
+
+template <int K> __device__ __forceinline__ void dot2b(const bf16* wrow, const bf16* a0, const bf16* a1, int lane, float& s0, float& s1) {
+    float p0 = 0.f, p1 = 0.f;
+#pragma unroll
+    for (int kk = 0; kk < K / 512; ++kk) { float wf[8], x0[8], x1[8]; unpack8(*(const v4u*)(wrow + kk * 512 + lane * 8), wf); unpack8(*(const v4u*)(a0 + kk * 512 + lane * 8), x0); unpack8(*(const v4u*)(a1 + kk * 512 + lane * 8), x1);
+#pragma unroll
+        for (int e = 0; e < 8; ++e) { p0 += wf[e] * x0[e]; p1 += wf[e] * x1[e]; } }
+    s0 = wave_sum(p0); s1 = wave_sum(p1);
+}
+template <int K> __device__ __forceinline__ void dot2f(const bf16* wrow, const float* a0, const float* a1, int lane, float& s0, float& s1) {
+    float p0 = 0.f, p1 = 0.f;
+#pragma unroll
+    for (int kk = 0; kk < K / 512; ++kk) { float wf[8]; unpack8(*(const v4u*)(wrow + kk * 512 + lane * 8), wf);
+        const f32x4 xa = *(const f32x4*)(a0 + kk * 512 + lane * 8), xb = *(const f32x4*)(a0 + kk * 512 + lane * 8 + 4), ya = *(const f32x4*)(a1 + kk * 512 + lane * 8), yb = *(const f32x4*)(a1 + kk * 512 + lane * 8 + 4);
+#pragma unroll
+        for (int e = 0; e < 4; ++e) { p0 += wf[e] * xa[e] + wf[4 + e] * xb[e]; p1 += wf[e] * ya[e] + wf[4 + e] * yb[e]; } }
+    s0 = wave_sum(p0); s1 = wave_sum(p1);
 }
 
 struct Args { const float* in[33]; float* out; unsigned char* ws; };
@@ -410,13 +443,83 @@
 
 typedef const __attribute__((address_space(4))) Args* KArgsP;
 __device__ __forceinline__ KArgsP kargs() { KArgsP p = (KArgsP)__builtin_amdgcn_kernarg_segment_ptr(); asm volatile("" : "+s"(p)); return p; }
+#define RWKV_C_UNIT(unit) do { \
+            const int c0 = unit % NCH, bh = unit / NCH, b = bh >> 3, h = bh & 7, row0 = chunk_row0(b, c0), prow = (c0 == 1) ? NREAL + 64 * b + 63 : row0 - 1, tq = wave, c = lane, hc = h * 64 + c; \
+            float vs[8]; \
+            { \
+                float vv[9], g0[9], g1[9]; \
+_Pragma("unroll") \
+                for (int i = 0; i < 9; ++i) { \
+                    const bool valid = (c0 > 0) || (8 * tq + i > 0); \
+                    const int rr_ = 8 * tq + i - 1; const bf16* p = PROJ + (size_t)(rr_ >= 0 ? row0 + rr_ : (valid ? prow : row0)) * PROJW; \
+                    vv[i] = valid ? bf2f(p[C_V + hc]) : 0.f; g0[i] = valid ? bf2f(p[C_GD + c]) : 0.f; g1[i] = valid ? bf2f(p[C_GD + 64 + c]) : 0.f; \
+                } \
+                const float muv = mu[C_V + hc], mg0 = mu[C_GD + c], mg1 = mu[C_GD + 64 + c]; \
+_Pragma("unroll") \
+                for (int u = 0; u < 8; ++u) { \
+                    vs[u] = vv[u + 1] + (vv[u] - vv[u + 1]) * muv; \
+                    *(LAS bf16*)(SG + ((8 * tq + u) * 136 + c) * 2) = (bf16)f2bf(sigm(g0[u + 1] + (g0[u] - g0[u + 1]) * mg0)); \
+                    *(LAS bf16*)(SG + ((8 * tq + u) * 136 + 64 + c) * 2) = (bf16)f2bf(sigm(g1[u + 1] + (g1[u] - g1[u + 1]) * mg1)); \
+                } \
+            } \
+ \
+_Pragma("unroll") \
+            for (int e = 0; e < 2; ++e) { \
+                const int tx = txb + e, xs = 16 * tx + 4 * lq; \
+                f32x4 v = {0.f, 0.f, 0.f, 0.f}; \
+                if (c0 > 0) { \
+                    const bf16* sp = S0B + (size_t)(unit - 1) * 4096; const bf16* qp = QT + (size_t)unit * 4096; \
+_Pragma("unroll") \
+                    for (int kq = 0; kq < 2; ++kq) { \
+                        const v2u s0 = *(const v2u*)(sp + ((tx * 4 + 2 * kq + (lq >> 1)) * 64 + 16 * (2 * (lq & 1)) + lj) * 4); \
+                        const v2u s1 = *(const v2u*)(sp + ((tx * 4 + 2 * kq + (lq >> 1)) * 64 + 16 * (2 * (lq & 1) + 1) + lj) * 4); \
+                        const v4u sw = {s0.x, s0.y, s1.x, s1.y}; \
+                        const bf16x8 qf = *(const bf16x8*)(qp + yy * 64 + 32 * kq + 8 * lq); \
+                        v = __builtin_amdgcn_mfma_f32_16x16x32_bf16(__builtin_bit_cast(bf16x8, sw), qf, v, 0, 0, 0); \
+                    } \
+                } \
+                const v2u yl = *(const v2u*)(YR + (size_t)(row0 + yy) * RW + h * 64 + xs); \
+                v[0] += __uint_as_float(yl.x << 16); v[1] += __uint_as_float(yl.x & 0xffff0000u); v[2] += __uint_as_float(yl.y << 16); v[3] += __uint_as_float(yl.y & 0xffff0000u); \
+                *(f32x4*)(Yf + yy * 68 + xs) = v; \
+            } \
+            __syncthreads(); \
+ \
+_Pragma("unroll") \
+            for (int e = 0; e < 2; ++e) { \
+                const int x0 = 16 * (txb + e), xs = x0 + 4 * lq; \
+                f32x4 v = {0.f, 0.f, 0.f, 0.f}; \
+_Pragma("unroll") \
+                for (int kq = 0; kq < 4; ++kq) { \
+                    const bf16x8 fg = *(const bf16x8*)(GUPT + (size_t)(h * 64 + x0 + lj) * 128 + 32 * kq + 8 * lq); \
+                    const bf16x8 fs = *(const LAS bf16x8*)(SG + ((y0 + lj) * 136 + 32 * kq + 8 * lq) * 2); \
+                    v = __builtin_amdgcn_mfma_f32_16x16x32_bf16(fg, fs, v, 0, 0, 0); \
+                } \
+                *(f32x4*)(Gf32 + yy * 68 + xs) = v; \
+            } \
+            __syncthreads(); \
+            { \
+                const float lg = ln_g[hc], lb = ln_b[hc]; \
+_Pragma("unroll") \
+                for (int u = 0; u < 8; ++u) { \
+                    const int t = 8 * tq + u; \
+                    const float y = Yf[t * 68 + c]; const float mean = wave_sum(y) * (1.f / 64.f); const float dv = y - mean; const float var = wave_sum(dv * dv) * (1.f / 64.f); \
+                    const float yn = dv * rsqrtf(var + 64e-5f) * lg + lb; \
+                    const float bonus = BON[(size_t)(row0 + t) * 8 + h] * vs[u]; \
+                    YR[(size_t)(row0 + t) * RW + hc] = (bf16)f2bf((yn + bonus) * Gf32[t * 68 + c]); \
+                } \
+            } \
+            __syncthreads(); \
+} while (0)
+#define RWKV_C_DEFS const float* mu = ka->in[5]; const float* ln_g = ka->in[14]; const float* ln_b = ka->in[15]; \
+        LAS unsigned char* SG = ldsl; float* Yf = (float*)(lds + 17408); float* Gf32 = Yf + 64 * 68; \
+        const int ty = wave >> 1, txb = 2 * (wave & 1), lj = lane & 15, lq = lane >> 4, y0 = 16 * ty, yy = y0 + lj;
 #define PHASE_PTRS KArgsP ka = kargs(); unsigned char* ws = ka->ws; \
     const float* x = ka->in[0]; const float* meta = ka->in[1]; \
     bf16* WIN_T = (bf16*)(ws + WO_WIN); bf16* WBR_T = (bf16*)(ws + WO_WBR); bf16* WGLU_T = (bf16*)(ws + WO_WGLU); bf16* WOUT_T = (bf16*)(ws + WO_WOUT); \
     bf16* WUP_T = (bf16*)(ws + WO_WUP); bf16* WDN_T = (bf16*)(ws + WO_WDN); \
     bf16* HN = (bf16*)(ws + WS_HN); bf16* PROJ = (bf16*)(ws + WS_PROJ); \
     bf16* GF = (bf16*)(ws + WS_GF); bf16* HF = (bf16*)(ws + WS_HF); bf16* YR = (bf16*)(ws + WS_YR); bf16* QT = (bf16*)(ws + WS_QT); float* BON = (float*)(ws + WS_BON); \
-    bf16* BRT = (bf16*)(ws + WO_BRT); bf16* CRT = (bf16*)(ws + WO_CRT); float* LAM = (float*)(ws + WO_LAM); float* LAM64 = (float*)(ws + WO_LAM64); float* ZB = (float*)(ws + WS_Z); float* X0B = (float*)(ws + WS_X0); bf16* S0B = (bf16*)(ws + WS_S0); \
+    bf16* BRT = (bf16*)(ws + WO_BRT); bf16* CRT = (bf16*)(ws + WO_CRT); float* LAM = (float*)(ws + WO_LAM); float* LAM64 = (float*)(ws + WO_LAM64); float* ZB = (float*)(ws + WS_Z); float* X0B = (float*)(ws + WS_X0); bf16* S0B = (bf16*)(ws + WS_S0); float* YBm = (float*)(ws + 65536); float* MIXINm = YBm + 2048; float* MIXm = YBm + 4096; float* HN2m = YBm + 6144; \
     bf16* WUPT = (bf16*)(ws + WO_WUPT); bf16* AUPT = (bf16*)(ws + WO_AUPT); bf16* GUPT = (bf16*)(ws + WO_GUPT); \
     bf16* YB = (bf16*)(ws + WS_YB); bf16* MIXIN = (bf16*)(ws + WS_MIXIN); bf16* MIX = (bf16*)(ws + WS_MIX); bf16* HN2 = (bf16*)(ws + WS_HN2); bf16* UP = (bf16*)(ws + WS_UP); bf16* FB = (bf16*)(ws + WS_F);
 __global__ void __launch_bounds__(512, 2) mega(Args a_unused) {
@@ -497,19 +600,15 @@
         float* tot = (float*)(lds + MISC_OFF); float* WCs = tot + 512;
         float* WLf = (float*)(lds + 13 * OPB); float* ALf = WLf + 64 * 68;
         const int ty = wave >> 1, txb = 2 * (wave & 1), lj = lane & 15, lq = lane >> 4, y0 = 16 * ty, yy = y0 + lj;
-        for (int rep_ = 0; rep_ < REP2; ++rep_)
+        RawA raw;
+        if ((int)blockIdx.x < NUNIT) a0_load(raw, PROJ, blockIdx.x, wave, lane);
         for (int unit = blockIdx.x; unit < NUNIT; unit += G) {
-            const int c0 = unit % NCH, bh = unit / NCH, b = bh >> 3, h = bh & 7, row0 = chunk_row0(b, c0), prow = (c0 == 1) ? NREAL + 64 * b + 63 : row0 - 1, tq = wave, c = lane, hc = h * 64 + c;
+            const int c0 = unit % NCH, bh = unit / NCH, b = bh >> 3, h = bh & 7, row0 = chunk_row0(b, c0), tq = wave, c = lane, hc = h * 64 + c;
             float rs[8], ks[8], vs[8];
             {
                 float rv[9], kv[9], vv[9], wdv[9], adv[9];
 #pragma unroll
-                for (int i = 0; i < 9; ++i) {
-                    const bool valid = (c0 > 0) || (8 * tq + i > 0);
-                    const int rr_ = 8 * tq + i - 1; const bf16* p = PROJ + (size_t)(rr_ >= 0 ? row0 + rr_ : (valid ? prow : row0)) * PROJW;
-                    rv[i] = valid ? bf2f(p[hc]) : 0.f; kv[i] = valid ? bf2f(p[C_K + hc]) : 0.f; vv[i] = valid ? bf2f(p[C_V + hc]) : 0.f;
-                    wdv[i] = valid ? bf2f(p[C_WD + c]) : 0.f; adv[i] = valid ? bf2f(p[C_AD + c]) : 0.f;
-                }
+                for (int i = 0; i < 9; ++i) { rv[i] = bf2f(raw.r[i]); kv[i] = bf2f(raw.k[i]); vv[i] = bf2f(raw.v[i]); wdv[i] = bf2f(raw.w[i]); adv[i] = bf2f(raw.a[i]); }
                 const float mur = mu[hc], muk = mu[C_K + hc], muv = mu[C_V + hc], muw = mu[C_WD + c], mua = mu[C_AD + c];
 #pragma unroll
                 for (int u = 0; u < 8; ++u) {
@@ -519,6 +618,7 @@
                     *(LAS bf16*)(SLOT(12) + ((8 * tq + u) * OP + c) * 2) = (bf16)f2bf(ad);
                 }
             }
+            if (unit + G < NUNIT) a0_load(raw, PROJ, unit + G, wave, lane);
             __syncthreads();
 #pragma unroll
             for (int e = 0; e < 2; ++e) {
@@ -572,24 +672,25 @@
             f32x4 Pacc[2];
 #pragma unroll
             for (int e = 0; e < 2; ++e) {
-                const int x0 = 16 * (txb + e), xs = x0 + 4 * lq; const f32x4 z = {0.f, 0.f, 0.f, 0.f};
-                f32x4 v = tmm(SLOT(1), x0, SLOT(0), y0, z, lane);
+                const int tx = txb + e, x0 = 16 * tx, xs = x0 + 4 * lq; const f32x4 z = {0.f, 0.f, 0.f, 0.f};
+                const bool lo = tx <= ty, up = ty <= tx;
+                f32x4 v = lo ? tmm(SLOT(1), x0, SLOT(0), y0, z, lane) : z;
 #pragma unroll
                 for (int r = 0; r < 4; ++r) { v[r] = (xs + r < yy) ? v[r] : 0.f; Pacc[e][r] = ((xs + r == yy) ? 1.f : 0.f) - v[r]; }
                 st4(SLOT(11), yy, xs, v); st4(SLOT(15), yy, xs, Pacc[e]);
-                v = tmm(SLOT(0), x0, SLOT(1), y0, z, lane);
+                v = up ? tmm(SLOT(0), x0, SLOT(1), y0, z, lane) : z;
 #pragma unroll
                 for (int r = 0; r < 4; ++r) v[r] = (yy < xs + r) ? v[r] : 0.f;
                 st4(SLOT(12), yy, xs, v);
-                v = tmm(SLOT(2), x0, SLOT(0), y0, z, lane);
+                v = lo ? tmm(SLOT(2), x0, SLOT(0), y0, z, lane) : z;
 #pragma unroll
                 for (int r = 0; r < 4; ++r) v[r] = (xs + r < yy) ? v[r] : 0.f;
                 st4(SLOT(8), yy, xs, v);
-                v = tmm(SLOT(1), x0, SLOT(3), y0, z, lane);
+                v = lo ? tmm(SLOT(1), x0, SLOT(3), y0, z, lane) : z;
 #pragma unroll
                 for (int r = 0; r < 4; ++r) v[r] = (xs + r <= yy) ? v[r] : 0.f;
                 st4(SLOT(9), yy, xs, v);
-                v = tmm(SLOT(2), x0, SLOT(3), y0, z, lane);
+                v = lo ? tmm(SLOT(2), x0, SLOT(3), y0, z, lane) : z;
 #pragma unroll
                 for (int r = 0; r < 4; ++r) v[r] = (xs + r <= yy) ? v[r] : 0.f;
                 st4(SLOT(10), yy, xs, v);
@@ -597,18 +698,19 @@
             __syncthreads();
 #pragma unroll
             for (int e = 0; e < 2; ++e) {
-                const int x0 = 16 * (txb + e), xs = x0 + 4 * lq; const f32x4 z = {0.f, 0.f, 0.f, 0.f};
-                st4(SLOT(13), yy, xs, tmm(SLOT(12), x0, SLOT(11), y0, z, lane));
-                st4(SLOT(14), yy, xs, tmm(SLOT(11), x0, SLOT(12), y0, z, lane));
-                st4(SLOT(1), yy, xs, tmm(SLOT(8), x0, SLOT(7), y0, z, lane));
+                const int tx = txb + e, x0 = 16 * tx, xs = x0 + 4 * lq; const f32x4 z = {0.f, 0.f, 0.f, 0.f};
+                st4(SLOT(13), yy, xs, tx <= ty ? tmmk(SLOT(12), x0, SLOT(11), y0, z, lane, tx <= 1, ty >= 2) : z);
+                st4(SLOT(14), yy, xs, ty <= tx ? tmmk(SLOT(11), x0, SLOT(12), y0, z, lane, ty <= 1, tx >= 2) : z);
+                st4(SLOT(1), yy, xs, tmmk(SLOT(8), x0, SLOT(7), y0, z, lane, true, tx >= 2));
             }
             __syncthreads();
 #define NEUMANN_STAGE(LT_cur, L_cur, P_cur, P_nxt, L_nxt, LT_nxt, DO_SQ, DO_SQ_L) \
             _Pragma("unroll") for (int e = 0; e < 2; ++e) { \
-                const int x0 = 16 * (txb + e), xs = x0 + 4 * lq; const f32x4 z = {0.f, 0.f, 0.f, 0.f}; \
-                Pacc[e] = tmm(SLOT(LT_cur), x0, SLOT(P_cur), y0, Pacc[e], lane); st4(SLOT(P_nxt), yy, xs, Pacc[e]); \
-                if (DO_SQ_L) st4(SLOT(L_nxt), yy, xs, tmm(SLOT(LT_cur), x0, SLOT(L_cur), y0, z, lane)); \
-                if (DO_SQ) st4(SLOT(LT_nxt), yy, xs, tmm(SLOT(L_cur), x0, SLOT(LT_cur), y0, z, lane)); \
+                const int tx = txb + e, x0 = 16 * tx, xs = x0 + 4 * lq; const f32x4 z = {0.f, 0.f, 0.f, 0.f}; \
+                if (tx <= ty) Pacc[e] = tmmk(SLOT(LT_cur), x0, SLOT(P_cur), y0, Pacc[e], lane, tx <= 1, ty >= 2); \
+                st4(SLOT(P_nxt), yy, xs, Pacc[e]); \
+                if (DO_SQ_L) st4(SLOT(L_nxt), yy, xs, tx <= ty ? tmmk(SLOT(LT_cur), x0, SLOT(L_cur), y0, z, lane, tx <= 1, ty >= 2) : z); \
+                if (DO_SQ) st4(SLOT(LT_nxt), yy, xs, ty <= tx ? tmmk(SLOT(L_cur), x0, SLOT(LT_cur), y0, z, lane, ty <= 1, tx >= 2) : z); \
             } __syncthreads();
             NEUMANN_STAGE(14, 13, 15, 16, 11, 12, true, true)
             NEUMANN_STAGE(12, 11, 16, 15, 13, 14, true, true)
@@ -617,9 +719,9 @@
             NEUMANN_STAGE(14, 13, 15, 16, 11, 12, false, false)
 #pragma unroll
             for (int e = 0; e < 2; ++e) {
-                const int x0 = 16 * (txb + e), xs = x0 + 4 * lq; const f32x4 z = {0.f, 0.f, 0.f, 0.f};
-                st4(SLOT(0), yy, xs, tmm(SLOT(16), x0, SLOT(4), y0, z, lane));
-                f32x4 v = tmm(SLOT(16), x0, SLOT(1), y0, z, lane);
+                const int tx = txb + e, x0 = 16 * tx, xs = x0 + 4 * lq; const f32x4 z = {0.f, 0.f, 0.f, 0.f};
+                st4(SLOT(0), yy, xs, tmmk(SLOT(16), x0, SLOT(4), y0, z, lane, true, tx >= 2));
+                f32x4 v = tmmk(SLOT(16), x0, SLOT(1), y0, z, lane, true, tx >= 2);
                 st4(SLOT(2), yy, xs, -v);
             }
             __syncthreads();
@@ -633,11 +735,11 @@
                 *(v2u*)(GF + (size_t)unit * 4096 + ((ty * 2 + (tx >> 1)) * 64 + lane) * 8 + 4 * (tx & 1)) = (v2u){pk2(v[0], v[1]), pk2(v[2], v[3])};
                 v = tmm(SLOT(5), x0, SLOT(2), y0, z, lane); v = tmm(SLOT(6), x0, SLOT(7), y0, v, lane);
                 *(v2u*)(HF + (size_t)unit * 4096 + ((ty * 4 + tx) * 64 + lane) * 4) = (v2u){pk2(v[0], v[1]), pk2(v[2], v[3])};
-                v = tmm(SLOT(0), x0, SLOT(9), y0, z, lane);
+                v = tmmk(SLOT(0), x0, SLOT(9), y0, z, lane, true, ty >= 2);
                 { const v2u rd = *(const LAS v2u*)(SLOT(3) + (yy * OP + xs) * 2);
                   v[0] = __uint_as_float(rd.x << 16) - v[0]; v[1] = __uint_as_float(rd.x & 0xffff0000u) - v[1]; v[2] = __uint_as_float(rd.y << 16) - v[2]; v[3] = __uint_as_float(rd.y & 0xffff0000u) - v[3]; }
                 *(v2u*)(QT + (size_t)unit * 4096 + yy * 64 + xs) = (v2u){pk2(v[0], v[1]), pk2(v[2], v[3])};
-                v = tmm(SLOT(2), x0, SLOT(9), y0, z, lane); v = tmm(SLOT(7), x0, SLOT(10), y0, v, lane);
+                v = tmmk(SLOT(2), x0, SLOT(9), y0, z, lane, true, ty >= 2); v = tmmk(SLOT(7), x0, SLOT(10), y0, v, lane, true, ty >= 2);
                 *(v2u*)(YR + (size_t)(row0 + yy) * RW + h * 64 + xs) = (v2u){pk2(v[0], v[1]), pk2(v[2], v[3])};
             }
             __syncthreads();
@@ -710,96 +812,53 @@
             }
         }
     }
+    if (blockIdx.x >= 48 && blockIdx.x < 56) { RWKV_C_DEFS const int munit = ((int)blockIdx.x - 48) * NCH; RWKV_C_UNIT(munit); }
+    if (blockIdx.x >= 56 && blockIdx.x < 60) s5_unit<true>((((int)blockIdx.x - 56) * 8 + wave) * NCH, PROJ, BRT, CRT, LAM, ka->in[24], ZB, X0B, ldsl + wave * 14592, lane);
     }
     xcd_barrier(xb);
     { PHASE_PTRS
     {
-        const float* mu = ka->in[5]; const float* ln_g = ka->in[14]; const float* ln_b = ka->in[15];
-        LAS unsigned char* SG = ldsl; float* Yf = (float*)(lds + 17408); float* Gf32 = Yf + 64 * 68;
-        const int ty = wave >> 1, txb = 2 * (wave & 1), lj = lane & 15, lq = lane >> 4, y0 = 16 * ty, yy = y0 + lj;
-        for (int unit = blockIdx.x; unit < NUNIT; unit += G) for (int rep_ = 0; rep_ < REP4; ++rep_) {
-            const int c0 = unit % NCH, bh = unit / NCH, b = bh >> 3, h = bh & 7, row0 = chunk_row0(b, c0), prow = (c0 == 1) ? NREAL + 64 * b + 63 : row0 - 1, tq = wave, c = lane, hc = h * 64 + c;
-            float vs[8];
-            {
-                float vv[9], g0[9], g1[9];
-#pragma unroll
-                for (int i = 0; i < 9; ++i) {
-                    const bool valid = (c0 > 0) || (8 * tq + i > 0);
-                    const int rr_ = 8 * tq + i - 1; const bf16* p = PROJ + (size_t)(rr_ >= 0 ? row0 + rr_ : (valid ? prow : row0)) * PROJW;
-                    vv[i] = valid ? bf2f(p[C_V + hc]) : 0.f; g0[i] = valid ? bf2f(p[C_GD + c]) : 0.f; g1[i] = valid ? bf2f(p[C_GD + 64 + c]) : 0.f;
-                }
-                const float muv = mu[C_V + hc], mg0 = mu[C_GD + c], mg1 = mu[C_GD + 64 + c];
-#pragma unroll
-                for (int u = 0; u < 8; ++u) {
-                    vs[u] = vv[u + 1] + (vv[u] - vv[u + 1]) * muv;
-                    *(LAS bf16*)(SG + ((8 * tq + u) * 136 + c) * 2) = (bf16)f2bf(sigm(g0[u + 1] + (g0[u] - g0[u + 1]) * mg0));
-                    *(LAS bf16*)(SG + ((8 * tq + u) * 136 + 64 + c) * 2) = (bf16)f2bf(sigm(g1[u + 1] + (g1[u] - g1[u + 1]) * mg1));
-                }
-            }
-#pragma unroll
-            for (int e = 0; e < 2; ++e) {
-                const int tx = txb + e, xs = 16 * tx + 4 * lq;
-                f32x4 v = {0.f, 0.f, 0.f, 0.f};
-                if (c0 > 0) {
-                    const bf16* sp = S0B + (size_t)(unit - 1) * 4096; const bf16* qp = QT + (size_t)unit * 4096;
-#pragma unroll
-                    for (int kq = 0; kq < 2; ++kq) {
-                        const v2u s0 = *(const v2u*)(sp + ((tx * 4 + 2 * kq + (lq >> 1)) * 64 + 16 * (2 * (lq & 1)) + lj) * 4);
-                        const v2u s1 = *(const v2u*)(sp + ((tx * 4 + 2 * kq + (lq >> 1)) * 64 + 16 * (2 * (lq & 1) + 1) + lj) * 4);
-                        const v4u sw = {s0.x, s0.y, s1.x, s1.y};
-                        const bf16x8 qf = *(const bf16x8*)(qp + yy * 64 + 32 * kq + 8 * lq);
-                        v = __builtin_amdgcn_mfma_f32_16x16x32_bf16(__builtin_bit_cast(bf16x8, sw), qf, v, 0, 0, 0);
-                    }
-                }
-                const v2u yl = *(const v2u*)(YR + (size_t)(row0 + yy) * RW + h * 64 + xs);
-                v[0] += __uint_as_float(yl.x << 16); v[1] += __uint_as_float(yl.x & 0xffff0000u); v[2] += __uint_as_float(yl.y << 16); v[3] += __uint_as_float(yl.y & 0xffff0000u);
-                *(f32x4*)(Yf + yy * 68 + xs) = v;
-            }
-            __syncthreads();
-#pragma unroll
-            for (int e = 0; e < 2; ++e) {
-                const int x0 = 16 * (txb + e), xs = x0 + 4 * lq;
-                f32x4 v = {0.f, 0.f, 0.f, 0.f};
-#pragma unroll
-                for (int kq = 0; kq < 4; ++kq) {
-                    const bf16x8 fg = *(const bf16x8*)(GUPT + (size_t)(h * 64 + x0 + lj) * 128 + 32 * kq + 8 * lq);
-                    const bf16x8 fs = *(const LAS bf16x8*)(SG + ((y0 + lj) * 136 + 32 * kq + 8 * lq) * 2);
-                    v = __builtin_amdgcn_mfma_f32_16x16x32_bf16(fg, fs, v, 0, 0, 0);
-                }
-                *(f32x4*)(Gf32 + yy * 68 + xs) = v;
-            }
-            __syncthreads();
-            {
-                const float lg = ln_g[hc], lb = ln_b[hc];
-#pragma unroll
-                for (int u = 0; u < 8; ++u) {
-                    const int t = 8 * tq + u;
-                    const float y = Yf[t * 68 + c]; const float mean = wave_sum(y) * (1.f / 64.f); const float dv = y - mean; const float var = wave_sum(dv * dv) * (1.f / 64.f);
-                    const float yn = dv * rsqrtf(var + 64e-5f) * lg + lb;
-                    const float bonus = BON[(size_t)(row0 + t) * 8 + h] * vs[u];
-                    if (rep_ == REP4 - 1) YR[(size_t)(row0 + t) * RW + hc] = (bf16)f2bf((yn + bonus) * Gf32[t * 68 + c]);
-                }
-            }
-            __syncthreads();
-        }
-        for (int wu = gw; wu < S5UNITS; wu += NGW) s5_unit<true>(wu, PROJ, BRT, CRT, LAM, ka->in[24], ZB, X0B, ldsl + wave * 14592, lane);
-    }
-    }
-    xcd_barrier(xb);
-    { PHASE_PTRS
-    { pg8::Gemm g{PROJ + C_U, WGLU_T, MP, 2 * D, RW, PROJW, RW}; pg8::StaticOrder S; S.init(MP, 2 * D, G, (int)blockIdx.x);
+        RWKV_C_DEFS
+        for (int u4 = blockIdx.x; u4 < NB * 8 * (NCH - 1); u4 += G) { const int unit = (u4 >> 7) * NCH + (u4 & 127) + 1; RWKV_C_UNIT(unit); }
+        for (int wu = gw; wu < S5UNITS; wu += NGW) if (wu % NCH != 0) s5_unit<true>(wu, PROJ, BRT, CRT, LAM, ka->in[24], ZB, X0B, ldsl + wave * 14592, lane);
+        for (int n = gw; n < D; n += NGW) {
+            const int d = 256 * (n >> 7) + (n & 127); const bf16* y0p = PROJ + (size_t)(NREAL + 62) * PROJW + C_U; float a0, a1, b0, b1;
+            dot2b<512>(WGLU_T + (size_t)d * RW, y0p, y0p + PROJW, lane, a0, a1); dot2b<512>(WGLU_T + (size_t)(d + 128) * RW, y0p, y0p + PROJW, lane, b0, b1);
+            if (lane == 0) { YBm[n] = a0 * sigm(b0); YBm[D + n] = a1 * sigm(b1); } }
+    }
+    }
+    xcd_barrier(xb);
+    { PHASE_PTRS
+    { for (int n = gw; n < D; n += NGW) {
+          const bf16* y0p = YR + (size_t)(NREAL + 62) * RW; float a0, a1; dot2b<512>(WBR_T + (size_t)n * RW, y0p, y0p + RW, lane, a0, a1);
+          if (lane == 0) {
+#pragma unroll
+              for (int r = 0; r < 2; ++r) { const bf16* pg = PROJ + (size_t)(NREAL + 62 + r) * PROJW; MIXINm[r * D + n] = sigm(bf2f(pg[C_GA + n])) * (r ? a1 : a0) + sigm(bf2f(pg[C_GB + n])) * YBm[r * D + n]; } } }
+      pg8::Gemm g{PROJ + C_U, WGLU_T, NREAL, 2 * D, RW, PROJW, RW}; pg8::StaticOrder S; S.init(NREAL, 2 * D, G, (int)blockIdx.x);
       pg8::EpiF<FGlu> E{{YB}};
       pg8::gemm_phase<pg8::EpiF<FGlu>, pg8::StaticOrder, true, true>(ldsl, g, S, E); }
     }
     xcd_barrier(xb);
     { PHASE_PTRS
-    { pg8::Gemm g{YR, WBR_T, MP, D, RW, RW, RW}; pg8::StaticOrder S; S.init(MP, D, G, (int)blockIdx.x);
+    { for (int n = gw; n < D; n += NGW) { float a0, a1; dot2f<1024>(WOUT_T + (size_t)n * D, MIXINm, MIXINm + D, lane, a0, a1); if (lane == 0) { MIXm[n] = a0; MIXm[D + n] = a1; } }
+      pg8::Gemm g{YR, WBR_T, NREAL, D, RW, RW, RW}; pg8::StaticOrder S; S.init(NREAL, D, G, (int)blockIdx.x);
       pg8::EpiF<FMixin> E{{PROJ, YB, MIXIN}};
       pg8::gemm_phase<pg8::EpiF<FMixin>, pg8::StaticOrder, true, true>(ldsl, g, S, E); }
     }
     xcd_barrier(xb);
     { PHASE_PTRS
-    { pg8::Gemm g{MIXIN, WOUT_T, MP, D, D, D, D}; pg8::StaticOrder S; S.init(MP, D, G, (int)blockIdx.x);
+    { if (gw < 2) {
+          const float* mrw = MIXm + gw * D; const float* hsrc = meta + (size_t)(14 + gw) * D; const float* gp = ka->in[3]; const float* gf = ka->in[27];
+          f32x4 m[4], hv[4]; float ss = 0.f;
+#pragma unroll
+          for (int jj = 0; jj < 4; ++jj) { m[jj] = ((const f32x4*)mrw)[lane + 64 * jj]; hv[jj] = ((const f32x4*)hsrc)[lane + 64 * jj]; ss += (m[jj].x * m[jj].x + m[jj].y * m[jj].y) + (m[jj].z * m[jj].z + m[jj].w * m[jj].w); }
+          const float rstd = rsqrtf(wave_sum(ss) * (1.f / D) + 1e-6f); float s2 = 0.f;
+#pragma unroll
+          for (int jj = 0; jj < 4; ++jj) { const f32x4 g4 = ((const f32x4*)gp)[lane + 64 * jj]; hv[jj] = hv[jj] + m[jj] * rstd * g4; s2 += (hv[jj].x * hv[jj].x + hv[jj].y * hv[jj].y) + (hv[jj].z * hv[jj].z + hv[jj].w * hv[jj].w); }
+          const float rstd2 = rsqrtf(wave_sum(s2) * (1.f / D) + 1e-6f);
+#pragma unroll
+          for (int jj = 0; jj < 4; ++jj) { const f32x4 g4 = ((const f32x4*)gf)[lane + 64 * jj]; ((f32x4*)(HN2m + gw * D))[lane + 64 * jj] = hv[jj] * rstd2 * g4; } }
+      pg8::Gemm g{MIXIN, WOUT_T, NREAL, D, D, D, D}; pg8::StaticOrder S; S.init(NREAL, D, G, (int)blockIdx.x);
       pg8::EpiF<FStoreBf16> E{{MIX, D}};
       pg8::gemm_phase<pg8::EpiF<FStoreBf16>, pg8::StaticOrder, true, true>(ldsl, g, S, E); }
     }
@@ -807,9 +866,10 @@
     { PHASE_PTRS
     {
         const float* gp = ka->in[3]; const float* gf = ka->in[27];
-        for (int rep_ = 0; rep_ < REP8; ++rep_)
-        for (int row = gw; row < MP; row += NGW) {
-            const int j = row < NREAL ? 64 : ((row - NREAL) & 63);
+        for (int n = gw; n < DFF; n += NGW) { float a0, a1; dot2f<1024>(WUP_T + (size_t)n * D, HN2m, HN2m + D, lane, a0, a1);
+            if (lane == 0) { UP[(size_t)(NREAL + 62) * UPW + n] = (bf16)f2bf(a0); UP[(size_t)(NREAL + 63) * UPW + n] = (bf16)f2bf(a1); } }
+        for (int row = gw; row < NREAL; row += NGW) {
+            const int j = 64;
             v2u* o = (v2u*)(HN2 + (size_t)row * D) + lane;
             if (j < PADR) {
 #pragma unroll
@@ -836,7 +896,7 @@
     }
     xcd_barrier(xb);
     { PHASE_PTRS
-    { pg8::Gemm g{HN2, WUP_T, MP, UPW, D, D, D}; pg8::StaticOrder S; S.init(MP, UPW, G, (int)blockIdx.x);
+    { pg8::Gemm g{HN2, WUP_T, NREAL, UPW, D, D, D}; pg8::StaticOrder S; S.init(NREAL, UPW, G, (int)blockIdx.x);
       pg8::EpiF<FStoreBf16> E{{UP, UPW}};
       pg8::gemm_phase<pg8::EpiF<FStoreBf16>, pg8::StaticOrder, true, true>(ldsl, g, S, E); }
     }
@@ -846,7 +906,7 @@
         const float* cw = ka->in[30]; const float* cb = ka->in[31];
         const unsigned total = (unsigned)NREAL * (DFF / 8);
         for (unsigned idx = blockIdx.x * 512u + tid; idx < total; idx += (unsigned)G * 512u) {
-            const int row = (int)(idx / (unsigned)(DFF / 8)), c = (int)(idx % (unsigned)(DFF / 8)) * 8, j = row & (SEQ - 1), mrow = NREAL + 64 * (row >> 13) + 63;
+            const int row = (int)(idx / (unsigned)(DFF / 8)), c = (int)(idx % (unsigned)(DFF / 8)) * 8, j = row & (SEQ - 1), mrow = NREAL + 63;
             const bf16* p = UP + (size_t)row * UPW + c;
             float a0[8], a1[8], a2[8], gt[8], o[8];
             unpack8(*(const v4u*)p, a0); unpack8(*(const v4u*)(p + DFF), gt);
```

Result: faster. 2.007 ms (-6.9%).
